# Performance work log

Hardware: AMD Instinct MI355X
Metric: run time of the kernel (lower is better)

## Reference

```python
"""One inference step (DEPTH=1 layer) of a hybrid decoder whose token mixing is split into
parallel head groups (Hymba-style): a stick-breaking attention group and a multi-scale
pooling group. Both read the same RMS-normalised input via ONE combined input projection,
and their outputs are concatenated into ONE output projection. A gated ConvFFN (causal
depthwise conv, width 3) is the channel mixer. 16 learned meta tokens are prepended to
prompt sequences.

Inputs:
  x_prompt    (BATCH, SEQ, D_MODEL)        new prompt sequences (own tokens at positions 16..SEQ+15)
  x_sample    (DEC_BATCH, DEC_SEQ, D_MODEL) new tokens at positions PAST_LEN..PAST_LEN+DEC_SEQ-1
  cache_k     (N_POOL, PAGE_SIZE, H_A, DH)  paged stick-breaking keys
  cache_v     (N_POOL, PAGE_SIZE, H_A, DH)  paged stick-breaking values
  state_pool  (DEC_BATCH, POOL_STATE, D_POOL)  last 15 pooling-mixer input rows
  state_conv  (DEC_BATCH, CONV_W-1, 2*D_FF)    last 2 up-projected ConvFFN rows
  page_table  (DEC_BATCH, N_PAGES) int32
  weights (see setup_inputs)

Output tuple:
  y_prompt          (BATCH, SEQ, D_MODEL)
  y_sample          (DEC_BATCH, DEC_SEQ, D_MODEL)
  k_prompt          (BATCH, SEQ+16, H_A, DH)   key rows of meta + prompt tokens
  v_prompt          (BATCH, SEQ+16, H_A, DH)
  pool_prompt       (BATCH, POOL_STATE, D_POOL)
  conv_prompt       (BATCH, CONV_W-1, 2*D_FF)
  k_sample          (DEC_BATCH, DEC_SEQ, H_A, DH)
  v_sample          (DEC_BATCH, DEC_SEQ, H_A, DH)
  pool_sample       (DEC_BATCH, POOL_STATE, D_POOL)
  conv_sample       (DEC_BATCH, CONV_W-1, 2*D_FF)
"""
import jax, jax.numpy as jnp
from jax import lax

D_MODEL = 1024
BATCH = 4
SEQ = 4096
DEPTH = 1
DEC_BATCH = 32
DEC_SEQ = 1
PAST_LEN = 8192
PAGE_SIZE = 128

N_META = 16
D_MIX = D_MODEL
D_ATTN = D_MIX // 2
H_A = 8
DH = D_ATTN // H_A
D_POOL = D_MIX - D_ATTN
POOL_WINDOWS = (2, 4, 8, 16)
POOL_GROUPS = len(POOL_WINDOWS)
POOL_CH = D_POOL // POOL_GROUPS
POOL_STATE = max(POOL_WINDOWS) - 1
D_FF = 2816
CONV_W = 3
Q_BLOCK = 128
EPS = 1e-6
ATTN_SCALE = DH ** -0.5
SB_BIAS_INIT = -7.0


def rmsnorm(x, g):
    xf = x.astype(jnp.float32)
    r = lax.rsqrt(jnp.mean(xf * xf, axis=-1, keepdims=True) + EPS)
    return (xf * r * g.astype(jnp.float32)).astype(x.dtype)


def stick_breaking(q, k, v, q_pos, k_pos, sb_bias):
    """q (B,Q,H,DH); k,v (B,S,H,DH); sb_bias (H,); strictly causal: key s visible to query t iff s < t.
    A[t,s] = sigmoid(z_ts) * prod_{s<j<t} (1 - sigmoid(z_tj)), in log space."""
    z = jnp.einsum('bqhd,bkhd->bhqk', q.astype(jnp.float32), k.astype(jnp.float32)) * ATTN_SCALE
    z = z + sb_bias.astype(jnp.float32)[None, :, None, None]
    valid = k_pos[None, :] < q_pos[:, None]
    neg = jnp.where(valid, -jax.nn.softplus(z), 0.0)
    suffix = lax.cumsum(neg, axis=3, reverse=True) - neg
    a = jnp.where(valid, jnp.exp(jax.nn.log_sigmoid(z) + suffix), 0.0)
    o = jnp.einsum('bhqk,bkhd->bqhd', a, v.astype(jnp.float32))
    return o.astype(q.dtype)


def multiscale_pool(u, p0, n_keep, pool_w, pool_scale):
    """u (B,L,D_POOL) with absolute positions p0..p0+L-1; trailing-window means
    (cumulative-sum form, divided by the number of available positions) minus the
    token, per-group linear map, per-channel scale. Returns last n_keep rows."""
    B, L, _ = u.shape
    uf = u.astype(jnp.float32).reshape(B, L, POOL_GROUPS, POOL_CH)
    csum = jnp.cumsum(uf, axis=1)
    pos = p0 + jnp.arange(L)
    diffs = []
    for g, w in enumerate(POOL_WINDOWS):
        c = csum[:, :, g]
        lagged = jnp.pad(c, ((0, 0), (w, 0), (0, 0)))[:, :L]
        cnt = jnp.minimum(w, pos + 1).astype(jnp.float32)
        diffs.append((c - lagged) / cnt[None, :, None] - uf[:, :, g])
    d = jnp.stack(diffs, axis=2)[:, L - n_keep:]
    out = jnp.einsum('blgc,gce->blge', d, pool_w.astype(jnp.float32)) * pool_scale.astype(jnp.float32)
    return out.reshape(B, n_keep, D_POOL).astype(u.dtype)


def project_mix(h, w_in):
    B, L, _ = h.shape
    p = h @ w_in
    q = p[..., :D_ATTN].reshape(B, L, H_A, DH)
    k = p[..., D_ATTN:2 * D_ATTN].reshape(B, L, H_A, DH)
    v = p[..., 2 * D_ATTN:3 * D_ATTN].reshape(B, L, H_A, DH)
    u = p[..., 3 * D_ATTN:]
    return q, k, v, u


def conv_ffn(h, prefix, w_up, conv_w, conv_b, w_down):
    """Gated MLP with causal depthwise conv (width 3) between up-projection and activation."""
    up = h @ w_up
    L = up.shape[1]
    ext = jnp.concatenate([prefix.astype(up.dtype), up], axis=1)
    c = conv_b + sum(conv_w[i] * ext[:, i:i + L] for i in range(CONV_W))
    gate, val = c[..., :D_FF], c[..., D_FF:]
    out = (jax.nn.silu(gate) * val) @ w_down
    return out, ext[:, L + 2 - (CONV_W - 1):]


def setup_inputs(seed: int = 0) -> dict:
    key = jax.random.key(seed)
    ks = jax.random.split(key, 24)
    n_pages = PAST_LEN // PAGE_SIZE
    n_used = DEC_BATCH * n_pages
    n_pool = n_used + n_used // 4
    f32 = jnp.float32
    nrm = lambda k, shape, s: jax.random.normal(k, shape, f32) * s
    perm = jax.random.permutation(ks[0], n_pool)[:n_used]
    page_table = perm.reshape(DEC_BATCH, n_pages).astype(jnp.int32)
    return {
        "x_prompt": nrm(ks[1], (BATCH, SEQ, D_MODEL), 1.0),
        "x_sample": nrm(ks[2], (DEC_BATCH, DEC_SEQ, D_MODEL), 1.0),
        "cache_k": nrm(ks[3], (n_pool, PAGE_SIZE, H_A, DH), 1.0),
        "cache_v": nrm(ks[4], (n_pool, PAGE_SIZE, H_A, DH), 1.0),
        "state_pool": nrm(ks[5], (DEC_BATCH, POOL_STATE, D_POOL), 1.0),
        "state_conv": nrm(ks[6], (DEC_BATCH, CONV_W - 1, 2 * D_FF), 1.0),
        "page_table": page_table,
        "meta_tokens": nrm(ks[7], (N_META, D_MODEL), 1.0),
        "norm_mix_g": 1.0 + nrm(ks[8], (D_MODEL,), 0.05),
        "w_in": nrm(ks[9], (D_MODEL, 3 * D_ATTN + D_POOL), D_MODEL ** -0.5),
        "sb_bias": SB_BIAS_INIT + nrm(ks[19], (H_A,), 0.1),
        "pool_w": nrm(ks[10], (POOL_GROUPS, POOL_CH, POOL_CH), POOL_CH ** -0.5),
        "pool_scale": 1.0 + nrm(ks[11], (POOL_GROUPS, POOL_CH), 0.1),
        "w_out": nrm(ks[12], (D_MIX, D_MODEL), D_MIX ** -0.5),
        "norm_ffn_g": 1.0 + nrm(ks[13], (D_MODEL,), 0.05),
        "w_up": nrm(ks[14], (D_MODEL, 2 * D_FF), D_MODEL ** -0.5),
        "conv_w": nrm(ks[15], (CONV_W, 2 * D_FF), CONV_W ** -0.5),
        "conv_b": nrm(ks[16], (2 * D_FF,), 0.02),
        "w_down": nrm(ks[17], (D_FF, D_MODEL), D_FF ** -0.5),
        "norm_final_g": 1.0 + nrm(ks[18], (D_MODEL,), 0.05),
    }


def reference(x_prompt, x_sample, cache_k, cache_v, state_pool, state_conv, page_table,
              meta_tokens, norm_mix_g, w_in, sb_bias, pool_w, pool_scale, w_out, norm_ffn_g,
              w_up, conv_w, conv_b, w_down, norm_final_g):
    B = x_prompt.shape[0]
    T = N_META + SEQ
    n_blocks = SEQ // Q_BLOCK

    meta = jnp.broadcast_to(meta_tokens.astype(x_prompt.dtype)[None], (B, N_META, D_MODEL))
    xp = jnp.concatenate([meta, x_prompt], axis=1)
    for _ in range(DEPTH):
        h = rmsnorm(xp, norm_mix_g)
        q, k, v, u = project_mix(h, w_in)
        k_prompt, v_prompt = k, v
        k_pos = jnp.arange(T)
        o_meta = stick_breaking(q[:, :N_META], k[:, :N_META], v[:, :N_META],
                                jnp.arange(N_META), jnp.arange(N_META), sb_bias)
        q_blk = q[:, N_META:].reshape(B, n_blocks, Q_BLOCK, H_A, DH).transpose(1, 0, 2, 3, 4)
        qpos_blk = (N_META + jnp.arange(SEQ)).reshape(n_blocks, Q_BLOCK)
        o_real = lax.map(lambda a: stick_breaking(a[0], k, v, a[1], k_pos, sb_bias), (q_blk, qpos_blk))
        o_real = o_real.transpose(1, 0, 2, 3, 4).reshape(B, SEQ, H_A, DH)
        o_attn = jnp.concatenate([o_meta, o_real], axis=1).reshape(B, T, D_ATTN)
        o_pool = multiscale_pool(u, 0, T, pool_w, pool_scale)
        pool_prompt = u[:, T - POOL_STATE:]
        xp = xp + jnp.concatenate([o_attn, o_pool], axis=-1) @ w_out
        h2 = rmsnorm(xp, norm_ffn_g)
        zero_prefix = jnp.zeros((B, CONV_W - 1, 2 * D_FF), xp.dtype)
        f, conv_prompt = conv_ffn(h2, zero_prefix, w_up, conv_w, conv_b, w_down)
        xp = xp + f
    y_prompt = rmsnorm(xp, norm_final_g)[:, N_META:]

    DB, L = x_sample.shape[0], x_sample.shape[1]
    xs = x_sample
    for _ in range(DEPTH):
        h = rmsnorm(xs, norm_mix_g)
        q, k_new, v_new, u_new = project_mix(h, w_in)
        k_sample, v_sample = k_new, v_new
        k_past = cache_k[page_table].reshape(DB, PAST_LEN, H_A, DH)
        v_past = cache_v[page_table].reshape(DB, PAST_LEN, H_A, DH)
        k_all = jnp.concatenate([k_past.astype(k_new.dtype), k_new], axis=1)
        v_all = jnp.concatenate([v_past.astype(v_new.dtype), v_new], axis=1)
        o_attn = stick_breaking(q, k_all, v_all, PAST_LEN + jnp.arange(L),
                                jnp.arange(PAST_LEN + L), sb_bias).reshape(DB, L, D_ATTN)
        u_ext = jnp.concatenate([state_pool.astype(u_new.dtype), u_new], axis=1)
        o_pool = multiscale_pool(u_ext, PAST_LEN - POOL_STATE, L, pool_w, pool_scale)
        pool_sample = u_ext[:, u_ext.shape[1] - POOL_STATE:]
        xs = xs + jnp.concatenate([o_attn, o_pool], axis=-1) @ w_out
        h2 = rmsnorm(xs, norm_ffn_g)
        f, conv_sample = conv_ffn(h2, state_conv, w_up, conv_w, conv_b, w_down)
        xs = xs + f
    y_sample = rmsnorm(xs, norm_final_g)

    return (y_prompt, y_sample, k_prompt, v_prompt, pool_prompt, conv_prompt,
            k_sample, v_sample, pool_sample, conv_sample)
```

## Files before the change

### kernel.hip

```cpp
#include <hip/hip_runtime.h>
#include <stdint.h>
#include <stdio.h>
namespace pg8 {
#define PG8_LAS __attribute__((address_space(3)))
typedef unsigned short bf16_t;
typedef short bf16x8 __attribute__((ext_vector_type(8)));
typedef float f32x4 __attribute__((ext_vector_type(4)));
typedef unsigned u32x4 __attribute__((ext_vector_type(4)));
constexpr int BM = 256, BK = 64, HALF = 128, HTB = HALF * BK * 2  , STAGE_BYTES = 8 * HTB, NXCD = 8, WGM = 8;

__host__ __device__ __forceinline__ int lds_byte(int r, int c) { const int st = (r >> 4) * 2 + (c >> 5), rr = r & 15, cc = c & 31, ob = rr * 64 + cc * 2; return st * 1024 + (ob ^ (((ob >> 9) & 1) << 5)); }
__host__ __device__ __forceinline__ void stage_rc(int b, int& R, int& C) { const int st = b / 1024, sb = b % 1024, swz = sb ^ (((sb >> 9) & 1) << 5); R = (st >> 1) * 16 + swz / 64; C = (st & 1) * 32 + (swz % 64) / 2; }
__host__ __device__ __forceinline__ int perm32(int rho) { const int n = rho >> 4, i = rho & 15; return 8 * (i >> 2) + 4 * n + (i & 3); }

struct Unit { int pm, pn; };
struct Gemm { const bf16_t* A; const bf16_t* Bt; int M, N, K; };

struct StaticOrder {
    int nM, nN, nwg, G, c;
    __host__ __device__ void init(int M, int N, int G_, int c_) { nM = M / BM; nN = N / BM; nwg = nM * nN; G = G_; c = c_; }
    __host__ __device__ bool next(int i, Unit& u) const {
        const long L = (long)i * G + c; if (L >= nwg) return false;
        int wgid = (int)L; { const int q = nwg / NXCD, r = nwg % NXCD, xcd = wgid % NXCD, off = wgid / NXCD; wgid = (xcd < r ? xcd * (q + 1) : r * (q + 1) + (xcd - r) * q) + off; }
        const int nig = WGM * nN, gid = wgid / nig, fm = gid * WGM, gsz = (nM - fm) < WGM ? (nM - fm) : WGM;
        u.pm = fm + ((wgid % nig) % gsz); u.pn = (wgid % nig) / gsz; return true;
    }
    __device__ __forceinline__ void a_ready(const Unit&) const {}
    __device__ __forceinline__ void done(const Unit&) const {}
};

typedef float f32x2 __attribute__((ext_vector_type(2)));
typedef __bf16 bf16x2v __attribute__((ext_vector_type(2)));
typedef unsigned u32x2 __attribute__((ext_vector_type(2)));
__device__ __forceinline__ unsigned cvt_pk_bf16(float lo, float hi) { f32x2 v = {lo, hi}; bf16x2v b = __builtin_convertvector(v, bf16x2v); return __builtin_bit_cast(unsigned, b); }
__device__ __forceinline__ u32x4 pack8(const f32x4 a, const f32x4 b) { u32x4 w; w.x = cvt_pk_bf16(a[0], a[1]); w.y = cvt_pk_bf16(a[2], a[3]); w.z = cvt_pk_bf16(b[0], b[1]); w.w = cvt_pk_bf16(b[2], b[3]); return w; }
__device__ __forceinline__ int perm16(int x) { return (x < 4 || x >= 12) ? x : (x < 8 ? x + 4 : x - 4); }

struct EpiIn {
    static constexpr bool PERM = true, AFTER_DRAIN = false;
    bf16_t* Q; bf16_t* Kb; bf16_t* VT; float* U; float* kout; float* vout; float* poolout; float qscale;
    __device__ __forceinline__ void operator()(const f32x4 (&acc)[2][2][4][2], const Unit& u, int wr, int wc, int fr, int fq) const {
        const int kind = u.pn >> 1;
        const int ccb = (u.pn & 1) * 256 + wc * 32 + 8 * fq;
#pragma unroll
        for (int ai = 0; ai < 2; ++ai)
#pragma unroll
            for (int m = 0; m < 4; ++m) {
                const int row = u.pm * BM + ai * HALF + wr * 64 + m * 16 + fr;
                const int b = row >> 12, t = row & 4095;
#pragma unroll
                for (int bj = 0; bj < 2; ++bj) {
                    const int cc = ccb + bj * HALF;
                    const f32x4 v0 = acc[ai][bj][m][0], v1 = acc[ai][bj][m][1];
                    if (kind == 0) {
                        *(u32x4*)(Q + (size_t)row * 512 + cc) = pack8(v0 * qscale, v1 * qscale);
                    } else if (kind == 3) {
                        float* up = U + (size_t)row * 512 + cc; *(f32x4*)up = v0; *(f32x4*)(up + 4) = v1;
                        if (t >= 4081) { float* po = poolout + ((size_t)(b * 15 + (t - 4081))) * 512 + cc; *(f32x4*)po = v0; *(f32x4*)(po + 4) = v1; }
                    } else {
                        const int head = cc >> 6, d0 = cc & 63;
                        float* o = (kind == 1 ? kout : vout) + ((size_t)(b * 4112 + 16 + t) * 8 + head) * 64 + d0;
                        *(f32x4*)o = v0; *(f32x4*)(o + 4) = v1;
                        if (kind == 1) {
                            *(u32x4*)(Kb + ((size_t)(b * 8 + head) * 4128 + 32 + t) * 64 + d0) = pack8(v0, v1);
                        } else {
                            const int J = 1 + (t >> 5), kl = t & 31, pos = (kl & 16) | perm16(kl & 15);
                            bf16_t* vp = VT + (((size_t)(b * 8 + head) * 129 + J) * 64 + d0) * 32 + pos;
                            const u32x4 w = pack8(v0, v1);
                            vp[0 * 32] = (bf16_t)(w.x & 0xffffu); vp[1 * 32] = (bf16_t)(w.x >> 16); vp[2 * 32] = (bf16_t)(w.y & 0xffffu); vp[3 * 32] = (bf16_t)(w.y >> 16);
                            vp[4 * 32] = (bf16_t)(w.z & 0xffffu); vp[5 * 32] = (bf16_t)(w.z >> 16); vp[6 * 32] = (bf16_t)(w.w & 0xffffu); vp[7 * 32] = (bf16_t)(w.w >> 16);
                        }
                    }
                }
            }
    }
};

struct EpiOut {
    static constexpr bool PERM = false, AFTER_DRAIN = false;
    const float* xres; float* x1f; bf16_t* x1b; float* stat;
    __device__ __forceinline__ void operator()(const f32x4 (&acc)[2][2][4][2], const Unit& u, int wr, int wc, int fr, int fq) const {
#pragma unroll
        for (int ai = 0; ai < 2; ++ai)
#pragma unroll
            for (int m = 0; m < 4; ++m) {
                const int row = u.pm * BM + ai * HALF + wr * 64 + m * 16 + fr;
                float ss = 0.f;
#pragma unroll
                for (int bj = 0; bj < 2; ++bj)
#pragma unroll
                    for (int n = 0; n < 2; ++n) {
                        const int col = u.pn * BM + bj * HALF + wc * 32 + n * 16 + 4 * fq;
                        const size_t off = (size_t)row * 1024 + col;
                        const f32x4 x = acc[ai][bj][m][n] + *(const f32x4*)(xres + off);
                        *(f32x4*)(x1f + off) = x;
                        u32x2 w; w.x = cvt_pk_bf16(x[0], x[1]); w.y = cvt_pk_bf16(x[2], x[3]);
                        *(u32x2*)(x1b + off) = w;
                        ss += (x[0] * x[0] + x[1] * x[1]) + (x[2] * x[2] + x[3] * x[3]);
                    }
                ss += __shfl_xor(ss, 16); ss += __shfl_xor(ss, 32);
                if (fq == 0) stat[(size_t)row * 16 + u.pn * 4 + wc] = ss;
            }
    }
};

__device__ __forceinline__ float row_rstd(const float* stat, int row) {
    const f32x4 a = *(const f32x4*)(stat + (size_t)row * 16), b = *(const f32x4*)(stat + (size_t)row * 16 + 4), c = *(const f32x4*)(stat + (size_t)row * 16 + 8), d = *(const f32x4*)(stat + (size_t)row * 16 + 12);
    const float s = (((a[0] + a[1]) + (a[2] + a[3])) + ((b[0] + b[1]) + (b[2] + b[3]))) + (((c[0] + c[1]) + (c[2] + c[3])) + ((d[0] + d[1]) + (d[2] + d[3])));
    return 1.0f / sqrtf(s * (1.0f / 1024.0f) + 1e-6f);
}

struct EpiUpRaw {
    static constexpr bool PERM = true, AFTER_DRAIN = false;
    bf16_t* UP; const float* stat; float* convp;
    __device__ __forceinline__ void operator()(const f32x4 (&acc)[2][2][4][2], const Unit& u, int wr, int wc, int fr, int fq) const {
#pragma unroll
        for (int ai = 0; ai < 2; ++ai)
#pragma unroll
            for (int m = 0; m < 4; ++m) {
                const int row = u.pm * BM + ai * HALF + wr * 64 + m * 16 + fr;
                const float rs = row_rstd(stat, row);
                const int b = row >> 12, t = row & 4095;
#pragma unroll
                for (int bj = 0; bj < 2; ++bj) {
                    const int pc = u.pn * BM + bj * HALF + wc * 32 + 8 * fq;
                    const f32x4 v0 = acc[ai][bj][m][0] * rs, v1 = acc[ai][bj][m][1] * rs;
                    *(u32x4*)(UP + (size_t)row * 5632 + pc) = pack8(v0, v1);
                    if (t >= 4094) { float* o = convp + ((size_t)(b * 2 + (t - 4094))) * 5632 + bj * 2816 + u.pn * 128 + wc * 32 + 8 * fq; *(f32x4*)o = v0; *(f32x4*)(o + 4) = v1; }
                }
            }
    }
};

struct EpiDown {
    static constexpr bool PERM = false, AFTER_DRAIN = false;
    const float* x1f; float* x2f; float* stat;
    __device__ __forceinline__ void operator()(const f32x4 (&acc)[2][2][4][2], const Unit& u, int wr, int wc, int fr, int fq) const {
#pragma unroll
        for (int ai = 0; ai < 2; ++ai)
#pragma unroll
            for (int m = 0; m < 4; ++m) {
                const int row = u.pm * BM + ai * HALF + wr * 64 + m * 16 + fr;
                float ss = 0.f;
#pragma unroll
                for (int bj = 0; bj < 2; ++bj)
#pragma unroll
                    for (int n = 0; n < 2; ++n) {
                        const int col = u.pn * BM + bj * HALF + wc * 32 + n * 16 + 4 * fq;
                        const size_t off = (size_t)row * 1024 + col;
                        const f32x4 x = acc[ai][bj][m][n] + *(const f32x4*)(x1f + off);
                        *(f32x4*)(x2f + off) = x;
                        ss += (x[0] * x[0] + x[1] * x[1]) + (x[2] * x[2] + x[3] * x[3]);
                    }
                ss += __shfl_xor(ss, 16); ss += __shfl_xor(ss, 32);
                if (fq == 0) stat[(size_t)row * 16 + u.pn * 4 + wc] = ss;
            }
    }
};

template <class Epi, class Sched, bool ALIGN_EPI = false, bool SP2 = false>
__device__ __forceinline__ void gemm_phase(PG8_LAS unsigned char* lds, const Gemm g, const Sched& S, const Epi& E) {
    int tid_ = threadIdx.x; asm volatile("" : "+v"(tid_));
    const int tid = tid_, wid = __builtin_amdgcn_readfirstlane(tid >> 6), lane = tid & 63, wr = wid >> 2, wc = wid & 3, fr = lane & 15, fq = lane >> 4;
    const int K = g.K, nt = K / BK;
    unsigned voffA[2], voffB[2];
#pragma unroll
    for (int i = 0; i < 2; ++i) { int R, C; stage_rc(tid * 16 + i * 8192, R, C); const int Rb = Epi::PERM ? ((R & ~31) + perm32(R & 31)) : R;
        voffA[i] = (unsigned)(R * K + C) * 2u; voffB[i] = (unsigned)(Rb * K + C) * 2u; }
    const size_t kstep = (size_t)(BK * 2);
    const size_t hstep = (size_t)HALF * K * 2;
    const size_t tstep = 2 * hstep;
    const unsigned ldsw = (unsigned)wid * 1024u;
    const int aoff = lds_byte(wr * 64 + fr, fq * 8), boff = lds_byte(wc * 32 + fr, fq * 8);
#define PG8_SA(b, h) (((b) * 2 + (h)) * HTB)
#define PG8_SB(b, h) ((4 + (b) * 2 + (h)) * HTB)
#define PG8_STAGE(bufoff, gbase, voff) do { _Pragma("unroll") for (int _i = 0; _i < 2; ++_i) \
        __builtin_amdgcn_global_load_lds((const unsigned*)((const char*)(gbase) + (voff)[_i]), (PG8_LAS unsigned*)(lds + (bufoff) + ldsw + _i * 8192), 16, 0, 0); } while (0)
#define PG8_LDA(dst, b, h) do { _Pragma("unroll") for (int m = 0; m < 4; ++m) _Pragma("unroll") for (int k = 0; k < 2; ++k) dst[m][k] = *(const PG8_LAS bf16x8*)(lds + PG8_SA(b, h) + aoff + m * 2048 + k * 1024); } while (0)
#define PG8_LDB(dst, b, h) do { _Pragma("unroll") for (int n = 0; n < 2; ++n) _Pragma("unroll") for (int k = 0; k < 2; ++k) dst[n][k] = *(const PG8_LAS bf16x8*)(lds + PG8_SB(b, h) + boff + n * 2048 + k * 1024); } while (0)
#define PG8_MMA(ai, bj, At, Bt) do { __builtin_amdgcn_s_setprio(1); _Pragma("unroll") for (int m = 0; m < 4; ++m) _Pragma("unroll") for (int n = 0; n < 2; ++n) _Pragma("unroll") for (int k = 0; k < 2; ++k) \
        acc[ai][bj][m][n] = __builtin_amdgcn_mfma_f32_16x16x32_bf16(Bt[n][k], At[m][k], acc[ai][bj][m][n], 0, 0, 0); __builtin_amdgcn_s_setprio(0); } while (0)
#define PG8_WAIT_V(n) asm volatile("s_waitcnt vmcnt(" #n ")" ::: "memory")
#define PG8_WAIT_L(n) asm volatile("s_waitcnt lgkmcnt(" #n ")" ::: "memory")
#define PG8_BAR __builtin_amdgcn_s_barrier()
#define PG8_SCHED __builtin_amdgcn_sched_barrier(0)
    Unit cur, nxt; int ui = 0;
    if (!S.next(0, cur)) return;
    f32x4 acc[2][2][4][2];
#pragma unroll
    for (int a = 0; a < 2; ++a)
#pragma unroll
        for (int b = 0; b < 2; ++b)
#pragma unroll
            for (int m = 0; m < 4; ++m)
#pragma unroll
                for (int n = 0; n < 2; ++n) acc[a][b][m][n] = (f32x4){0.f, 0.f, 0.f, 0.f};
    bf16x8 At[4][2], B0[2][2], B1[2][2];
    const char* cA = (const char*)g.A + (size_t)cur.pm * tstep; const char* cB = (const char*)g.Bt + (size_t)cur.pn * tstep;
    S.a_ready(cur);
    if constexpr (SP2) {
        PG8_STAGE(PG8_SB(0, 0), cB, voffB); PG8_STAGE(PG8_SB(0, 1), cB + hstep, voffB); PG8_STAGE(PG8_SA(0, 0), cA, voffA); PG8_STAGE(PG8_SA(0, 1), cA + hstep, voffA);
        if (wr == 1) PG8_BAR;
        PG8_WAIT_V(2); PG8_BAR;
        PG8_STAGE(PG8_SB(1, 0), cB + kstep, voffB); PG8_STAGE(PG8_SA(1, 0), cA + kstep, voffA); PG8_STAGE(PG8_SB(1, 1), cB + hstep + kstep, voffB);
        PG8_WAIT_V(6); PG8_BAR;
    } else {
        PG8_STAGE(PG8_SB(0, 0), cB, voffB); PG8_STAGE(PG8_SA(0, 0), cA, voffA); PG8_STAGE(PG8_SB(0, 1), cB + hstep, voffB); PG8_STAGE(PG8_SA(0, 1), cA + hstep, voffA);
        if (wr == 1) PG8_BAR;
        PG8_WAIT_V(4); PG8_BAR;
        PG8_STAGE(PG8_SB(1, 0), cB + kstep, voffB); PG8_STAGE(PG8_SA(1, 0), cA + kstep, voffA); PG8_STAGE(PG8_SB(1, 1), cB + hstep + kstep, voffB);
        PG8_WAIT_V(6); PG8_BAR;
    }
    for (;;) {
        const bool has_next = S.next(ui + 1, nxt);
        const char* nA = has_next ? (const char*)g.A + (size_t)nxt.pm * tstep : cA; const char* nB = has_next ? (const char*)g.Bt + (size_t)nxt.pn * tstep : cB;
        for (int t = 0; t < nt; t += 2) {
            const bool last = (t == nt - 2);
            const char* a1 = cA + (size_t)(t + 1) * kstep;
            const char* a2 = last ? nA : cA + (size_t)(t + 2) * kstep; const char* b2 = last ? nB : cB + (size_t)(t + 2) * kstep;
            const char* a3 = a2 + kstep; const char* b3 = b2 + kstep;
            if (last && has_next) S.a_ready(nxt);
            if constexpr (SP2) {
            PG8_LDB(B0, 0, 0); PG8_LDB(B1, 0, 1); PG8_SCHED; PG8_LDA(At, 0, 0); PG8_STAGE(PG8_SA(1, 1), a1 + hstep, voffA);
            PG8_WAIT_V(8); PG8_WAIT_L(0); PG8_BAR; PG8_MMA(0, 0, At, B0); PG8_MMA(0, 1, At, B1); PG8_BAR; PG8_SCHED;
            PG8_LDA(At, 0, 1); PG8_STAGE(PG8_SB(0, 0), b2, voffB); PG8_STAGE(PG8_SB(0, 1), b2 + hstep, voffB); PG8_STAGE(PG8_SA(0, 0), a2, voffA);
            PG8_WAIT_V(8); PG8_WAIT_L(0); PG8_BAR; PG8_MMA(1, 0, At, B0); PG8_MMA(1, 1, At, B1); PG8_BAR; PG8_SCHED;
            PG8_LDB(B0, 1, 0); PG8_LDB(B1, 1, 1); PG8_SCHED; PG8_LDA(At, 1, 0); PG8_STAGE(PG8_SA(0, 1), a2 + hstep, voffA);
            PG8_WAIT_V(8); PG8_WAIT_L(0); PG8_BAR; PG8_MMA(0, 0, At, B0); PG8_MMA(0, 1, At, B1); PG8_BAR; PG8_SCHED;
            PG8_LDA(At, 1, 1); PG8_STAGE(PG8_SB(1, 0), b3, voffB); PG8_STAGE(PG8_SB(1, 1), b3 + hstep, voffB); PG8_STAGE(PG8_SA(1, 0), a3, voffA);
            PG8_WAIT_V(8); PG8_WAIT_L(0); PG8_BAR; PG8_MMA(1, 0, At, B0); PG8_MMA(1, 1, At, B1); PG8_BAR; PG8_SCHED;
            } else {
            PG8_LDB(B0, 0, 0); PG8_SCHED; PG8_LDA(At, 0, 0); PG8_STAGE(PG8_SA(1, 1), a1 + hstep, voffA);
            PG8_WAIT_L(8); PG8_BAR; PG8_WAIT_L(0); PG8_MMA(0, 0, At, B0); PG8_BAR; PG8_SCHED;
            PG8_LDB(B1, 0, 1); PG8_STAGE(PG8_SB(0, 0), b2, voffB);
            PG8_BAR; PG8_WAIT_L(0); PG8_MMA(0, 1, At, B1); PG8_BAR;
            PG8_LDA(At, 0, 1); PG8_STAGE(PG8_SA(0, 0), a2, voffA);
            PG8_BAR; PG8_WAIT_L(0); PG8_MMA(1, 0, At, B0); PG8_BAR; PG8_SCHED;
            PG8_STAGE(PG8_SB(0, 1), b2 + hstep, voffB);
            PG8_WAIT_V(6); PG8_BAR; PG8_MMA(1, 1, At, B1); PG8_BAR;
            PG8_LDB(B0, 1, 0); PG8_SCHED; PG8_LDA(At, 1, 0); PG8_STAGE(PG8_SA(0, 1), a2 + hstep, voffA);
            PG8_WAIT_L(8); PG8_BAR; PG8_WAIT_L(0); PG8_MMA(0, 0, At, B0); PG8_BAR; PG8_SCHED;
            PG8_LDB(B1, 1, 1); PG8_STAGE(PG8_SB(1, 0), b3, voffB);
            PG8_BAR; PG8_WAIT_L(0); PG8_MMA(0, 1, At, B1); PG8_BAR;
            PG8_LDA(At, 1, 1); PG8_STAGE(PG8_SA(1, 0), a3, voffA);
            PG8_BAR; PG8_WAIT_L(0); PG8_MMA(1, 0, At, B0); PG8_BAR; PG8_SCHED;
            PG8_STAGE(PG8_SB(1, 1), b3 + hstep, voffB);
            PG8_WAIT_V(6); PG8_BAR; PG8_MMA(1, 1, At, B1); PG8_BAR;
            }
        }
        if constexpr (ALIGN_EPI) { if (wr == 0) PG8_BAR; }
        if constexpr (!Epi::AFTER_DRAIN) { E(acc, cur, wr, wc, fr, fq); S.done(cur); }
        if (!has_next) break;
#pragma unroll
        for (int a = 0; a < 2; ++a)
#pragma unroll
            for (int b = 0; b < 2; ++b)
#pragma unroll
                for (int m = 0; m < 4; ++m)
#pragma unroll
                    for (int n = 0; n < 2; ++n) acc[a][b][m][n] = (f32x4){0.f, 0.f, 0.f, 0.f};
        cur = nxt; cA = nA; cB = nB; ++ui;
        if constexpr (ALIGN_EPI) { if (wr == 1) PG8_BAR; }
    }
    PG8_WAIT_V(0);
    if constexpr (!ALIGN_EPI) { if (wr == 0) PG8_BAR; }
    PG8_BAR;
    if constexpr (Epi::AFTER_DRAIN) { E.fused(acc, cur, wr, wc, fr, fq, lds, wid, lane); S.done(cur); }
#undef PG8_SA
#undef PG8_SB
#undef PG8_STAGE
#undef PG8_LDA
#undef PG8_LDB
#undef PG8_MMA
#undef PG8_WAIT_V
#undef PG8_WAIT_L
#undef PG8_BAR
#undef PG8_SCHED
}
}

constexpr int DM = 1024, NB = 4, SEQ = 4096, NMETA = 16, TT = SEQ + NMETA;
constexpr int DBATCH = 32, NPAGES = 64;
constexpr int DFF = 2816, DUP = 2 * DFF;
constexpr int MREAL = NB * SEQ;
constexpr int ROW_META = MREAL;
constexpr int ROW_SAMP = MREAL + 16;
constexpr int NROWS = MREAL + 48;
constexpr int KSTREAM = 32 + SEQ;
constexpr int NKT = KSTREAM / 32;
constexpr float LOG2E = 1.4426950408889634f;
constexpr float QSCALE = 0.125f * LOG2E;
constexpr int NWAVES = 8;

constexpr size_t MiB = 1u << 20;
constexpr size_t WS_CTL = 0, CTL_ZERO_BYTES = 1 * MiB;
constexpr size_t WS_WIN = 2 * MiB, WS_WOUT = 6 * MiB, WS_WUP = 8 * MiB, WS_WDN = 19 * MiB, WS_WPOOL = 25 * MiB;
constexpr size_t WS_QS = 26 * MiB, WS_PT = 26 * MiB + 128 * 1024, WS_ST1S = 26 * MiB + 256 * 1024, WS_ST2S = 26 * MiB + 320 * 1024, WS_PO = 27 * MiB;
constexpr size_t WS_ST1 = 28 * MiB, WS_ST2 = 30 * MiB;
constexpr size_t WS_H = 32 * MiB, WS_Q = 65 * MiB, WS_K = 82 * MiB, WS_VT = 99 * MiB, WS_U = 116 * MiB, WS_MIX = 149 * MiB;
constexpr size_t WS_X1F = 182 * MiB, WS_X1B = 247 * MiB, WS_G = 280 * MiB, WS_X2F = 369 * MiB, WS_UP = 434 * MiB, WS_END = 612 * MiB;
constexpr int CW_BAR = 4096;

constexpr size_t O_YP = 0, O_YS = O_YP + (size_t)NB * SEQ * DM, O_KP = O_YS + (size_t)DBATCH * DM, O_VP = O_KP + (size_t)NB * TT * 512, O_POOLP = O_VP + (size_t)NB * TT * 512,
                 O_CONVP = O_POOLP + (size_t)NB * 15 * 512, O_KS = O_CONVP + (size_t)NB * 2 * DUP, O_VS = O_KS + (size_t)DBATCH * 512, O_POOLS = O_VS + (size_t)DBATCH * 512,
                 O_CONVS = O_POOLS + (size_t)DBATCH * 15 * 512, O_END = O_CONVS + (size_t)DBATCH * 2 * DUP;

constexpr int RING_OFF = 0, RING_BYTES = 131072;
constexpr int LDSCTL_OFF = RING_BYTES, MISC_OFF = LDSCTL_OFF + 320;
constexpr int LDS_BYTES = 147456;

#define GAS __attribute__((address_space(1)))
#define LAS __attribute__((address_space(3)))
typedef unsigned short bf16;
typedef float f32x4 __attribute__((ext_vector_type(4)));
typedef float f32x2 __attribute__((ext_vector_type(2)));
typedef float f32x16 __attribute__((ext_vector_type(16)));
typedef short bf16x8 __attribute__((ext_vector_type(8)));
typedef unsigned u32x4 __attribute__((ext_vector_type(4)));
typedef unsigned u32x2 __attribute__((ext_vector_type(2)));
#define LDS_WAIT() asm volatile("s_waitcnt lgkmcnt(0)" ::: "memory")
using pg8::cvt_pk_bf16; using pg8::pack8; using pg8::perm16;
__device__ __forceinline__ float bf2f(unsigned short h) { return __uint_as_float((unsigned)h << 16); }
__device__ __forceinline__ unsigned short f2bf(float f) { return (unsigned short)(cvt_pk_bf16(f, 0.f) & 0xffffu); }

#define XB_TMO      128
#define XB_XCNT(j)  (256  + 64 * (j))
#define XB_XSUB(j)  (1280 + 64 * (j))
#define XB_XGEN(j)  (2304 + 64 * (j))
#define XB_TOP      3328
#define XB_TOPGEN   3392
#define XCD_BAR_WORDS 3456
#define XB_SPIN_CAP (1u << 18)

__device__ __forceinline__ unsigned xb_ld(unsigned* p)              { return __hip_atomic_load(p, __ATOMIC_RELAXED, __HIP_MEMORY_SCOPE_AGENT); }
__device__ __forceinline__ unsigned xb_add(unsigned* p, unsigned v) { return __hip_atomic_fetch_add(p, v, __ATOMIC_RELAXED, __HIP_MEMORY_SCOPE_AGENT); }
__device__ __forceinline__ unsigned xb_xcc_id() { return (unsigned)__builtin_amdgcn_s_getreg((3 << 11) | 20) & 0xFu; }
#define XB_SPIN(cond, bar) do { unsigned _sp = 0; while (cond) { __builtin_amdgcn_s_sleep(1); \
    if ((++_sp & 255u) == 0u) { if (xb_ld(&(bar)[XB_TMO])) break; if (_sp > XB_SPIN_CAP) { atomicAdd(&(bar)[XB_TMO], 1u); break; } } } } while (0)

struct XcdBarrier {
    unsigned* bar; unsigned x;
    volatile LAS unsigned* st;
};

__device__ __forceinline__ XcdBarrier xcd_barrier_post(unsigned* bar, volatile LAS unsigned* st) {
    XcdBarrier b; b.bar = bar; b.x = xb_xcc_id(); b.st = st;
    if (threadIdx.x == 0) (void)xb_add(&bar[XB_XCNT(b.x)], 1u);
    return b;
}
__device__ __forceinline__ void xcd_barrier_complete(unsigned* bar, unsigned x, unsigned& nloc, unsigned& nx) {
    const unsigned G = gridDim.x * gridDim.y * gridDim.z;
    unsigned sum, cnt, mine, sp = 0u;
    for (;;) {
        sum = 0u; cnt = 0u; mine = 0u;
#pragma unroll
        for (unsigned j = 0; j < 16; ++j) { const unsigned c = xb_ld(&bar[XB_XCNT(j)]); sum += c; cnt += (c > 0u) ? 1u : 0u; mine = (j == x) ? c : mine; }
        if (sum == G) break;
        __builtin_amdgcn_s_sleep(1);
        if ((++sp & 255u) == 0u) { if (xb_ld(&bar[XB_TMO])) break; if (sp > XB_SPIN_CAP) { atomicAdd(&bar[XB_TMO], 1u); break; } }
    }
    nloc = mine > 0u ? mine : 1u; nx = cnt > 0u ? cnt : 1u;
}

__device__ __forceinline__ void xcd_barrier(const XcdBarrier& b) {
    asm volatile("s_waitcnt vmcnt(0)" ::: "memory");
    __syncthreads();
    if (threadIdx.x == 0) {
        unsigned* bar = b.bar;
        __builtin_amdgcn_s_waitcnt(0);
        unsigned nloc = b.st[0], nx = b.st[1];
        if (nloc == 0u) { xcd_barrier_complete(bar, b.x, nloc, nx); b.st[0] = nloc; b.st[1] = nx; }
        const unsigned old = xb_add(&bar[XB_XSUB(b.x)], 1u);
        const unsigned gen = old / nloc;
        if (old + 1u == (gen + 1u) * nloc) {
            __builtin_amdgcn_fence(__ATOMIC_RELEASE, "agent");
            asm volatile("s_waitcnt vmcnt(0)" ::: "memory");
            const unsigned og = xb_add(&bar[XB_TOP], 1u);
            const unsigned tg = og / nx;
            if (og + 1u == (tg + 1u) * nx) xb_add(&bar[XB_TOPGEN], 1u);
            else XB_SPIN(xb_ld(&bar[XB_TOPGEN]) == tg, bar);
            __builtin_amdgcn_fence(__ATOMIC_ACQUIRE, "agent");
            xb_add(&bar[XB_XGEN(b.x)], 1u);
            asm volatile("s_waitcnt vmcnt(0)" ::: "memory");
        } else {
            XB_SPIN(xb_ld(&bar[XB_XGEN(b.x)]) == gen, bar);
            __builtin_amdgcn_fence(__ATOMIC_ACQUIRE, "agent");
            asm volatile("s_waitcnt vmcnt(0)" ::: "memory");
        }
    }
    __syncthreads();
}

struct Frame {
    LAS unsigned char* lds;
    volatile LAS unsigned* MISC;
    int tid, lane, wave, vcu, G;
};
__device__ __forceinline__ float wave_sum(float v) {
#pragma unroll
    for (int o = 1; o < 64; o <<= 1) v += __shfl_xor(v, o);
    return v;
}

__device__ __forceinline__ void p0_transpose_item(const float* W, int N, bf16* WT, int pitch, int out_row0, const float* kscale, const float* nscale, LAS float* scr, int k0, int n0, int lane) {
#pragma unroll 8
    for (int i = 0; i < 32; ++i) { const int kk = 2 * i + (lane >> 5), n = lane & 31; float v = W[(size_t)(k0 + kk) * N + n0 + n];
        if (kscale) v *= kscale[k0 + kk]; if (nscale) v *= nscale[n0 + n]; scr[kk * 33 + n] = v; }
    LDS_WAIT(); asm volatile("" ::: "memory");
    const int c = lane & 7;
#pragma unroll
    for (int j = 0; j < 4; ++j) { const int n = (lane >> 3) + 8 * j; const LAS float* s = scr + (8 * c) * 33 + n;
        u32x4 o; o.x = cvt_pk_bf16(s[0 * 33], s[1 * 33]); o.y = cvt_pk_bf16(s[2 * 33], s[3 * 33]); o.z = cvt_pk_bf16(s[4 * 33], s[5 * 33]); o.w = cvt_pk_bf16(s[6 * 33], s[7 * 33]);
        *(u32x4*)(WT + (size_t)(out_row0 + n) * pitch + k0 + 8 * c) = o; }
    LDS_WAIT(); asm volatile("" ::: "memory");
}
__device__ __forceinline__ void rms_row_to_bf16(const float* xrow, const float* gain, bf16* orow, int lane) {
    const f32x4* xr = (const f32x4*)xrow + lane; const f32x4* gr = (const f32x4*)gain + lane;
    f32x4 v[4]; float s = 0.f;
#pragma unroll
    for (int j = 0; j < 4; ++j) { v[j] = xr[64 * j]; s += (v[j].x * v[j].x + v[j].y * v[j].y) + (v[j].z * v[j].z + v[j].w * v[j].w); }
    const float rstd = 1.0f / sqrtf(wave_sum(s) * (1.f / 1024.f) + 1e-6f);
    u32x2* o8 = (u32x2*)orow + lane;
#pragma unroll
    for (int j = 0; j < 4; ++j) { const f32x4 g = gr[64 * j]; u32x2 w; w.x = cvt_pk_bf16(v[j].x * rstd * g.x, v[j].y * rstd * g.y); w.y = cvt_pk_bf16(v[j].z * rstd * g.z, v[j].w * rstd * g.w); o8[64 * j] = w; }
}
struct P0Args { const float *xp, *xs, *meta, *gmix, *win, *wout, *wup, *wdn, *gffn, *poolw, *pools, *spool, *sconv; bf16 *WIN, *WOUT, *WUP, *WDN, *WPOOL, *H, *Kb, *VT; float* out; };
__device__ __forceinline__ void p0_prologue(const Frame& F, const P0Args& a) {
    LAS float* scr = (LAS float*)(F.lds + RING_OFF + F.wave * 16384);
    const int gw = F.vcu * NWAVES + F.wave, NGW = F.G * NWAVES;
    constexpr int I_IN = 16 * 64, I_OUT = 16 * 32, I_UP = 16 * 176, I_DN = 44 * 32, I_POOL = 4 * 8;
    constexpr int NITEMS = I_IN + I_OUT + I_UP + I_DN + I_POOL;
    for (int it = gw; it < NITEMS; it += NGW) {
        int r = it;
        if (r < I_IN) { const int kb = r / 64, nb = r % 64; p0_transpose_item(a.win, 2048, a.WIN, 1024, 32 * nb, nullptr, nullptr, scr, 64 * kb, 32 * nb, F.lane); continue; } r -= I_IN;
        if (r < I_OUT) { const int kb = r / 32, nb = r % 32; p0_transpose_item(a.wout, 1024, a.WOUT, 1024, 32 * nb, nullptr, nullptr, scr, 64 * kb, 32 * nb, F.lane); continue; } r -= I_OUT;
        if (r < I_UP) { const int kb = r / 176, nb = r % 176; const int ch = 32 * nb, bj = ch / DFF, cc = ch % DFF;
            p0_transpose_item(a.wup, DUP, a.WUP, 1024, (cc / 128) * 256 + bj * 128 + (cc % 128), a.gffn, nullptr, scr, 64 * kb, 32 * nb, F.lane); continue; } r -= I_UP;
        if (r < I_DN) { const int kb = r / 32, nb = r % 32; p0_transpose_item(a.wdn, 1024, a.WDN, DFF, 32 * nb, nullptr, nullptr, scr, 64 * kb, 32 * nb, F.lane); continue; } r -= I_DN;
        { const int g = r / 8, q = r % 8, kb = q / 4, nb = q % 4; p0_transpose_item(a.poolw + (size_t)g * 128 * 128, 128, a.WPOOL + (size_t)g * 128 * 128, 128, 32 * nb, nullptr, a.pools + g * 128, scr, 64 * kb, 32 * nb, F.lane); }
    }
    for (int m = gw; m < NROWS; m += NGW) {
        const float* src = m < ROW_META ? a.xp + (size_t)m * DM : (m < ROW_SAMP ? a.meta + (size_t)(m - ROW_META) * DM : a.xs + (size_t)(m - ROW_SAMP) * DM);
        rms_row_to_bf16(src, a.gmix, a.H + (size_t)m * DM, F.lane);
    }
    const int gt = F.vcu * 512 + F.tid, NGT = F.G * 512;
    const u32x4 z4 = {0u, 0u, 0u, 0u};
    for (int i = gt; i < 4096; i += NGT) {
        { const int bh = i >> 7, q = i & 127; *(u32x4*)(a.Kb + (size_t)bh * KSTREAM * 64 + q * 8) = z4; }
        { const int bh = i >> 7, q = i & 127, d = q >> 1, hlf = q & 1; *(u32x4*)(a.VT + ((size_t)bh * NKT * 64 + d) * 32 + hlf * 8) = z4; }
    }
    for (int i = gt; i < DBATCH * 14 * 512; i += NGT) { const int s = i / (14 * 512), r = i % (14 * 512); a.out[O_POOLS + (size_t)s * 15 * 512 + r] = a.spool[(size_t)s * 15 * 512 + 512 + r]; }
    for (int i = gt; i < DBATCH * DUP; i += NGT) { const int s = i / DUP, c = i % DUP; a.out[O_CONVS + (size_t)s * 2 * DUP + c] = a.sconv[(size_t)s * 2 * DUP + DUP + c]; }
}

template <int NT>
__device__ __forceinline__ void small_gemm48(const Frame& F, const bf16* A, int lda, const bf16* Bt, int K, const int (&rb)[NT]) {
    const int fr = F.lane & 15, fq = F.lane >> 4;
    const int ksl = K / 8, k0 = F.wave * ksl;
    f32x4 acc[3][NT];
#pragma unroll
    for (int rt = 0; rt < 3; ++rt)
#pragma unroll
        for (int j = 0; j < NT; ++j) acc[rt][j] = (f32x4){0.f, 0.f, 0.f, 0.f};
    for (int ks = 0; ks < ksl; ks += 32) {
        const int kk = k0 + ks + 8 * fq;
        bf16x8 af[3], bfr[NT];
#pragma unroll
        for (int rt = 0; rt < 3; ++rt) af[rt] = *(const bf16x8*)(A + (size_t)(16 * rt + fr) * lda + kk);
#pragma unroll
        for (int j = 0; j < NT; ++j) bfr[j] = *(const bf16x8*)(Bt + (size_t)(rb[j] + fr) * K + kk);
#pragma unroll
        for (int rt = 0; rt < 3; ++rt)
#pragma unroll
            for (int j = 0; j < NT; ++j) acc[rt][j] = __builtin_amdgcn_mfma_f32_16x16x32_bf16(af[rt], bfr[j], acc[rt][j], 0, 0, 0);
    }
    LAS float* P = (LAS float*)(F.lds + RING_OFF);
    LAS float* T = (LAS float*)(F.lds + RING_OFF + 65536);
    constexpr int W = 16 * NT;
    __syncthreads();
#pragma unroll
    for (int rt = 0; rt < 3; ++rt)
#pragma unroll
        for (int j = 0; j < NT; ++j)
#pragma unroll
            for (int e = 0; e < 4; ++e) P[(F.wave * 48 + 16 * rt + 4 * fq + e) * W + 16 * j + fr] = acc[rt][j][e];
    __syncthreads();
    for (int idx = F.tid; idx < 48 * W; idx += 512) { float s = 0.f;
#pragma unroll
        for (int w = 0; w < 8; ++w) s += P[w * 48 * W + idx];
        T[idx] = s; }
    __syncthreads();
}

__device__ __forceinline__ bf16x8 pack8v(const f32x16& x, int s) {
    u32x4 p; p.x = cvt_pk_bf16(x[8 * s + 0], x[8 * s + 1]); p.y = cvt_pk_bf16(x[8 * s + 2], x[8 * s + 3]); p.z = cvt_pk_bf16(x[8 * s + 4], x[8 * s + 5]); p.w = cvt_pk_bf16(x[8 * s + 6], x[8 * s + 7]);
    return __builtin_bit_cast(bf16x8, p);
}
#define MFMA32(a, b, c) __builtin_amdgcn_mfma_f32_32x32x16_bf16((a), (b), (c), 0, 0, 0)
__device__ __forceinline__ void attn_block(const Frame& F, const bf16* Q, const bf16* Kb, const bf16* VT, bf16* Mix, float c0, int b, int h, int J0, int nq) {
    const int tid = F.tid, lane = F.lane, wave = F.wave;
    const int r32 = lane & 31, hi = lane >> 5;
    const int J = J0 + wave; const bool act = wave < nq;
    const int bh = b * 8 + h;
    const int pr = 32 * J + r32;
    const int qrow = (pr >= 32) ? (b * SEQ + pr - 32) : (ROW_META + (pr & 15));
    bf16x8 qf[4];
#pragma unroll
    for (int s = 0; s < 4; ++s) qf[s] = *(const bf16x8*)(Q + (size_t)(act ? qrow : 0) * 512 + h * 64 + 16 * s + 8 * hi);
    bf16x8 uf[2], ones;
#pragma unroll
    for (int ks = 0; ks < 2; ++ks)
#pragma unroll
        for (int j = 0; j < 8; ++j) uf[ks][j] = ((16 * ks + 8 * (j >> 2) + 4 * hi + (j & 3)) >= r32) ? (short)0x3F80 : (short)0;
#pragma unroll
    for (int j = 0; j < 8; ++j) ones[j] = (short)0x3F80;
    f32x16 c0v, tot, o0, o1;
#pragma unroll
    for (int i = 0; i < 16; ++i) { c0v[i] = c0; tot[i] = 0.f; o0[i] = 0.f; o1[i] = 0.f; }
    const int jtop = J0 + nq - 1;
    int ldst; const char* src;
    if (tid < 256) { const int row = tid >> 3, ch = tid & 7; ldst = row * 128 + ((ch ^ (row & 7)) << 4); src = (const char*)(Kb + (size_t)bh * KSTREAM * 64) + tid * 16; }
    else { const int t2 = tid - 256, d = t2 >> 2, ch = t2 & 3; ldst = 4096 + d * 64 + ((ch ^ ((d >> 2) & 3)) << 4); src = (const char*)(VT + (size_t)bh * NKT * 2048) + t2 * 16; }
    u32x4 stage = *(const u32x4*)(src + (size_t)jtop * 4096);
    int cur = 0;
    for (int jt = jtop; jt >= 0; --jt) {
        *(LAS u32x4*)(F.lds + RING_OFF + cur * 8192 + ldst) = stage;
        __syncthreads();
        if (jt > 0) stage = *(const u32x4*)(src + (size_t)(jt - 1) * 4096);
        if (act && jt <= J) {
            const LAS unsigned char* kb = F.lds + RING_OFF + cur * 8192;
            const LAS unsigned char* vb = kb + 4096;
            f32x16 z = c0v;
#pragma unroll
            for (int ks = 0; ks < 4; ++ks) { const bf16x8 a = *(const LAS bf16x8*)(kb + r32 * 128 + (((2 * ks + hi) ^ (r32 & 7)) << 4)); z = MFMA32(a, qf[ks], z); }
            const int lim_hi = (jt == J) ? r32 : 32, lim_lo = (jt == 0) ? 16 : 0;
            f32x16 sp;
#pragma unroll
            for (int i = 0; i < 16; ++i) { const int kr = (i & 3) + 8 * (i >> 2) + 4 * hi; const float e = __builtin_amdgcn_exp2f(z[i]); const float l = __builtin_amdgcn_logf(1.0f + e);
                sp[i] = (kr < lim_hi && kr >= lim_lo) ? l : 0.f; }
            const bf16x8 sp0 = pack8v(sp, 0), sp1 = pack8v(sp, 1);
            f32x16 cum = MFMA32(uf[0], sp0, tot); cum = MFMA32(uf[1], sp1, cum);
            tot = MFMA32(ones, sp0, tot); tot = MFMA32(ones, sp1, tot);
            f32x16 av;
#pragma unroll
            for (int i = 0; i < 16; ++i) { const int kr = (i & 3) + 8 * (i >> 2) + 4 * hi; const float p = __builtin_amdgcn_exp2f(z[i] - cum[i]); av[i] = (kr < lim_hi && kr >= lim_lo) ? p : 0.f; }
            const bf16x8 a0 = pack8v(av, 0), a1 = pack8v(av, 1);
            { const int d = r32;      const bf16x8 v0 = *(const LAS bf16x8*)(vb + d * 64 + (((0 + hi) ^ ((d >> 2) & 3)) << 4)), v1 = *(const LAS bf16x8*)(vb + d * 64 + (((2 + hi) ^ ((d >> 2) & 3)) << 4)); o0 = MFMA32(v0, a0, o0); o0 = MFMA32(v1, a1, o0); }
            { const int d = 32 + r32; const bf16x8 v0 = *(const LAS bf16x8*)(vb + d * 64 + (((0 + hi) ^ ((d >> 2) & 3)) << 4)), v1 = *(const LAS bf16x8*)(vb + d * 64 + (((2 + hi) ^ ((d >> 2) & 3)) << 4)); o1 = MFMA32(v0, a0, o1); o1 = MFMA32(v1, a1, o1); }
        }
        cur ^= 1;
    }
    if (act && (J >= 1 || (b == 0 && r32 >= 16))) {
        bf16* ob = Mix + (size_t)qrow * 1024 + h * 64;
#pragma unroll
        for (int g = 0; g < 4; ++g) {
            u32x2 w0; w0.x = cvt_pk_bf16(o0[4 * g], o0[4 * g + 1]); w0.y = cvt_pk_bf16(o0[4 * g + 2], o0[4 * g + 3]); *(u32x2*)(ob + 8 * g + 4 * hi) = w0;
            u32x2 w1; w1.x = cvt_pk_bf16(o1[4 * g], o1[4 * g + 1]); w1.y = cvt_pk_bf16(o1[4 * g + 2], o1[4 * g + 3]); *(u32x2*)(ob + 32 + 8 * g + 4 * hi) = w1;
        }
    }
    __syncthreads();
}

template <int W>
__device__ __forceinline__ void pool_rows(const float* U, int b, int t0, int col, LAS bf16* dT, int lane) {
    f32x2 ring[W]; f32x2 S = {0.f, 0.f};
#pragma unroll
    for (int i = 0; i < W; ++i) ring[i] = (f32x2){0.f, 0.f};
#pragma unroll
    for (int j = -(W - 1); j < 32; ++j) {
        const int tt = t0 + j;
        const int srow = tt >= 0 ? b * SEQ + tt : ROW_META + 16 + tt;
        const f32x2 v = *(const f32x2*)(U + (size_t)srow * 512 + col);
        const int slot = (j + W - 1) % W;
        S = S + (v - ring[slot]); ring[slot] = v;
        if (j >= 0) { const f32x2 d = S * (1.0f / W) - v; *(LAS unsigned*)(dT + j * 136 + 2 * lane) = cvt_pk_bf16(d.x, d.y); }
    }
}
__device__ __forceinline__ void pool_unit(const Frame& F, const float* U, const bf16* WPOOL, bf16* Mix, int pm, int g) {
    const int lane = F.lane, fr = lane & 15, fq = lane >> 4;
    LAS bf16* dT = (LAS bf16*)(F.lds + RING_OFF + F.wave * 8704);
    const int row0 = pm * 256 + F.wave * 32, b = row0 >> 12, t0 = row0 & 4095, col = 128 * g + 2 * lane;
    if (g == 0) pool_rows<2>(U, b, t0, col, dT, lane); else if (g == 1) pool_rows<4>(U, b, t0, col, dT, lane); else if (g == 2) pool_rows<8>(U, b, t0, col, dT, lane); else pool_rows<16>(U, b, t0, col, dT, lane);
    LDS_WAIT(); asm volatile("" ::: "memory");
    bf16x8 af[2][4];
#pragma unroll
    for (int rt = 0; rt < 2; ++rt)
#pragma unroll
        for (int ks = 0; ks < 4; ++ks) af[rt][ks] = *(const LAS bf16x8*)(dT + (16 * rt + fr) * 136 + 32 * ks + 8 * fq);
    const bf16* wp = WPOOL + (size_t)g * 128 * 128;
#pragma unroll 2
    for (int ct = 0; ct < 8; ++ct) {
        bf16x8 bfr[4];
#pragma unroll
        for (int ks = 0; ks < 4; ++ks) bfr[ks] = *(const bf16x8*)(wp + (size_t)(16 * ct + fr) * 128 + 32 * ks + 8 * fq);
#pragma unroll
        for (int rt = 0; rt < 2; ++rt) {
            f32x4 acc = {0.f, 0.f, 0.f, 0.f};
#pragma unroll
            for (int ks = 0; ks < 4; ++ks) acc = __builtin_amdgcn_mfma_f32_16x16x32_bf16(bfr[ks], af[rt][ks], acc, 0, 0, 0);
            u32x2 w; w.x = cvt_pk_bf16(acc[0], acc[1]); w.y = cvt_pk_bf16(acc[2], acc[3]);
            *(u32x2*)(Mix + (size_t)(row0 + 16 * rt + fr) * 1024 + 512 + 128 * g + 16 * ct + 4 * fq) = w;
        }
    }
    LDS_WAIT(); asm volatile("" ::: "memory");
}

template <int CTRL> __device__ __forceinline__ float dppf(float x) { return __builtin_bit_cast(float, __builtin_amdgcn_mov_dpp(__builtin_bit_cast(int, x), CTRL, 0xf, 0xf, true)); }
__device__ __forceinline__ float readlane_f(float x, int l) { return __builtin_bit_cast(float, __builtin_amdgcn_readlane(__builtin_bit_cast(int, x), l)); }
__device__ __forceinline__ float row16_sum(float x) {
    x += dppf<0xB1>(x); x += dppf<0x4E>(x); x += dppf<0x141>(x); x += dppf<0x128>(x); return x;
}
__device__ __forceinline__ void decode_item(const float* QS, const float* ck, const float* cv, const int* ptab, float* PO, float* PT, float c0, int b, int pg, int h, int lane) {
    const int c = lane & 15, g = lane >> 4;
    const f32x4 q = *(const f32x4*)(QS + b * 512 + h * 64 + 4 * c);
    float carry = 0.f; f32x4 oacc = {0.f, 0.f, 0.f, 0.f};
    for (int pi = 3; pi >= 0; --pi) {
        const int page = ptab[b * NPAGES + 4 * pg + pi];
        const size_t base = (((size_t)page * 128 + 32 * g) * 8 + h) * 64 + 4 * c;
        const float* kb = ck + base; const float* vb = cv + base;
        float S = 0.f; f32x4 acc = {0.f, 0.f, 0.f, 0.f};
#pragma unroll 8
        for (int i = 31; i >= 0; --i) {
            const f32x4 kv = __builtin_nontemporal_load((const f32x4*)(kb + i * 512));
            const f32x4 vv = __builtin_nontemporal_load((const f32x4*)(vb + i * 512));
            float d = (kv.x * q.x + kv.y * q.y) + (kv.z * q.z + kv.w * q.w);
            d = row16_sum(d);
            const float z = d + c0, e = __builtin_amdgcn_exp2f(z), sp = __builtin_amdgcn_logf(1.0f + e);
            S += sp;
            const float a = __builtin_amdgcn_exp2f(z - S);
            acc = acc + vv * a;
        }
        const float t0 = readlane_f(S, 0), t1 = readlane_f(S, 16), t2 = readlane_f(S, 32), t3 = readlane_f(S, 48);
        const float corr = carry + (g < 3 ? t3 : 0.f) + (g < 2 ? t2 : 0.f) + (g < 1 ? t1 : 0.f);
        oacc = oacc + acc * __builtin_amdgcn_exp2f(-corr);
        carry += (t0 + t1) + (t2 + t3);
    }
#pragma unroll
    for (int k = 0; k < 4; ++k) { float v = oacc[k]; v += __shfl_xor(v, 16); v += __shfl_xor(v, 32); oacc[k] = v; }
    const int it = b * 16 + pg;
    if (g == 0) *(f32x4*)(PO + ((size_t)it * 8 + h) * 64 + 4 * c) = oacc;
    if (lane == 0) PT[it * 8 + h] = carry;
}

__device__ __forceinline__ void side_pool(const Frame& F, const float* U, const float* spool, const bf16* WPOOL, bf16* Mix) {
    LAS bf16* dS = (LAS bf16*)(F.lds + RING_OFF);
    for (int idx = F.tid; idx < 48 * 256; idx += 512) {
        const int r = idx >> 8, col = 2 * (idx & 255), g = col >> 7, W = 2 << g;
        f32x2 s = {0.f, 0.f}, cur; float inv;
        if (r < 16) { const int cnt = (r + 1) < W ? (r + 1) : W; cur = *(const f32x2*)(U + (size_t)(ROW_META + r) * 512 + col);
            for (int i = 0; i < cnt; ++i) s = s + *(const f32x2*)(U + (size_t)(ROW_META + r - i) * 512 + col);
            inv = 1.0f / (float)cnt; }
        else { const int sm = r - 16; cur = *(const f32x2*)(U + (size_t)(ROW_SAMP + sm) * 512 + col); s = cur;
            for (int i = 1; i < W; ++i) s = s + *(const f32x2*)(spool + ((size_t)sm * 15 + (15 - i)) * 512 + col);
            inv = 1.0f / (float)W; }
        const f32x2 d = s * inv - cur;
        *(LAS unsigned*)(dS + r * 520 + col) = cvt_pk_bf16(d.x, d.y);
    }
    __syncthreads();
    const int fr = F.lane & 15, fq = F.lane >> 4;
    for (int p = F.wave; p < 96; p += 8) {
        const int rt = p / 32, ct = p % 32, g = ct >> 3;
        f32x4 acc = {0.f, 0.f, 0.f, 0.f};
#pragma unroll
        for (int ks = 0; ks < 4; ++ks) {
            const bf16x8 a = *(const LAS bf16x8*)(dS + (16 * rt + fr) * 520 + 128 * g + 32 * ks + 8 * fq);
            const bf16x8 bq = *(const bf16x8*)(WPOOL + ((size_t)g * 128 + 16 * (ct & 7) + fr) * 128 + 32 * ks + 8 * fq);
            acc = __builtin_amdgcn_mfma_f32_16x16x32_bf16(bq, a, acc, 0, 0, 0);
        }
        u32x2 w; w.x = cvt_pk_bf16(acc[0], acc[1]); w.y = cvt_pk_bf16(acc[2], acc[3]);
        *(u32x2*)(Mix + (size_t)(ROW_META + 16 * rt + fr) * 1024 + 512 + 16 * ct + 4 * fq) = w;
    }
    __syncthreads();
}

struct Args { const void* in[20]; float* out; unsigned char* ws; };
__device__ __forceinline__ float silu_f(float x) { return x * __builtin_amdgcn_rcpf(1.0f + __builtin_amdgcn_exp2f(-x * LOG2E)); }

__global__ void __launch_bounds__(NWAVES * 64, 2) hymba_fwd(Args args) {
    extern __shared__ __attribute__((aligned(16))) unsigned char lds[];
    Frame F;
    F.lds = (LAS unsigned char*)lds;
    F.MISC = (volatile LAS unsigned*)(F.lds + MISC_OFF);
    F.tid = threadIdx.x; F.lane = F.tid & 63; F.wave = __builtin_amdgcn_readfirstlane(F.tid >> 6);
    F.G = gridDim.x; { const int bx = blockIdx.x; F.vcu = (F.G % 8 == 0) ? (bx % 8) * (F.G / 8) + bx / 8 : bx; }
    typedef __attribute__((address_space(4))) const Args CArgs;
    CArgs* const KA = (CArgs*)__builtin_amdgcn_kernarg_segment_ptr();
#define PHASE_PTRS() CArgs* A_ = KA; asm volatile("" : "+s"(A_)); unsigned char* const ws = A_->ws; float* const out = A_->out; (void)ws; (void)out
#define INP(T, i) ((const T*)A_->in[i])
#define x_prompt INP(float, 0)
#define x_sample INP(float, 1)
#define cache_k INP(float, 2)
#define cache_v INP(float, 3)
#define state_pool INP(float, 4)
#define state_conv INP(float, 5)
#define page_table INP(int, 6)
#define meta_tokens INP(float, 7)
#define norm_mix_g INP(float, 8)
#define w_in INP(float, 9)
#define sb_bias INP(float, 10)
#define pool_w INP(float, 11)
#define pool_scale INP(float, 12)
#define w_out INP(float, 13)
#define norm_ffn_g INP(float, 14)
#define w_up INP(float, 15)
#define conv_w INP(float, 16)
#define conv_b INP(float, 17)
#define w_down INP(float, 18)
#define norm_final_g INP(float, 19)
#define WIN ((bf16*)(ws + WS_WIN))
#define WOUT ((bf16*)(ws + WS_WOUT))
#define WUP ((bf16*)(ws + WS_WUP))
#define WDN ((bf16*)(ws + WS_WDN))
#define WPOOL ((bf16*)(ws + WS_WPOOL))
#define QS ((float*)(ws + WS_QS))
#define PT ((float*)(ws + WS_PT))
#define ST1S ((float*)(ws + WS_ST1S))
#define ST2S ((float*)(ws + WS_ST2S))
#define PO ((float*)(ws + WS_PO))
#define ST1 ((float*)(ws + WS_ST1))
#define ST2 ((float*)(ws + WS_ST2))
#define Hb ((bf16*)(ws + WS_H))
#define Qb ((bf16*)(ws + WS_Q))
#define Kb ((bf16*)(ws + WS_K))
#define VT ((bf16*)(ws + WS_VT))
#define Ub ((float*)(ws + WS_U))
#define Mix ((bf16*)(ws + WS_MIX))
#define X1F ((float*)(ws + WS_X1F))
#define X1B ((bf16*)(ws + WS_X1B))
#define Gb ((bf16*)(ws + WS_G))
#define X2F ((float*)(ws + WS_X2F))
#define UPb ((bf16*)(ws + WS_UP))

    for (int u = F.tid; u < (LDS_BYTES - LDSCTL_OFF) / 4; u += NWAVES * 64) ((LAS unsigned*)(F.lds + LDSCTL_OFF))[u] = 0u;
    __syncthreads();
    XcdBarrier bar; { PHASE_PTRS(); bar = xcd_barrier_post((unsigned*)(ws + WS_CTL) + CW_BAR, F.MISC + 8); }
    LAS float* T = (LAS float*)(F.lds + RING_OFF + 65536);

    { PHASE_PTRS();
    {
        P0Args a{x_prompt, x_sample, meta_tokens, norm_mix_g, w_in, w_out, w_up, w_down, norm_ffn_g, pool_w, pool_scale, state_pool, state_conv, WIN, WOUT, WUP, WDN, WPOOL, Hb, Kb, VT, out};
        p0_prologue(F, a);
    }
    }
    xcd_barrier(bar);

    { PHASE_PTRS();
    for (int it = blockIdx.x; it < 128; it += F.G) {
        const int rb[1] = {16 * it};
        small_gemm48<1>(F, Hb + (size_t)ROW_META * DM, DM, WIN, DM, rb);
        const int kind = it >> 5;
        for (int idx = F.tid; idx < 768; idx += 512) {
            const int r = idx >> 4, c = idx & 15, cc = (16 * it + c) & 511, head = cc >> 6, d = cc & 63; const float v = T[idx];
            if (r < 16) {
                if (kind == 0) Qb[(size_t)(ROW_META + r) * 512 + cc] = f2bf(v * QSCALE);
                else if (kind == 3) Ub[(size_t)(ROW_META + r) * 512 + cc] = v;
                else {
                    const bf16 hv = f2bf(v);
#pragma unroll
                    for (int b = 0; b < NB; ++b) {
                        out[(kind == 1 ? O_KP : O_VP) + ((size_t)(b * TT + r) * 8 + head) * 64 + d] = v;
                        if (kind == 1) Kb[((size_t)(b * 8 + head) * KSTREAM + 16 + r) * 64 + d] = hv;
                        else VT[(((size_t)(b * 8 + head) * NKT + 0) * 64 + d) * 32 + 16 + perm16(r)] = hv;
                    }
                }
            } else {
                const int s = r - 16;
                if (kind == 0) QS[s * 512 + cc] = v * QSCALE;
                else if (kind == 1) out[O_KS + s * 512 + cc] = v;
                else if (kind == 2) out[O_VS + s * 512 + cc] = v;
                else { Ub[(size_t)(ROW_SAMP + s) * 512 + cc] = v; out[O_POOLS + ((size_t)s * 15 + 14) * 512 + cc] = v; }
            }
        }
    }
    __syncthreads();
    {
        pg8::Gemm g{Hb, WIN, MREAL, 2048, DM}; pg8::StaticOrder S; S.init(MREAL, 2048, F.G, (int)blockIdx.x);
        pg8::EpiIn E{Qb, Kb, VT, Ub, out + O_KP, out + O_VP, out + O_POOLP, QSCALE};
        pg8::gemm_phase<pg8::EpiIn, pg8::StaticOrder, true, true>(F.lds + RING_OFF, g, S, E);
    }
    }
    xcd_barrier(bar);

    { PHASE_PTRS();
    {
        const int st = F.vcu >> 3, p = F.vcu & 7, b = st >> 3, h = st & 7;
        const float c0 = sb_bias[h] * LOG2E;
        attn_block(F, Qb, Kb, VT, Mix, c0, b, h, 8 * (15 - p) + 1, 8);
        attn_block(F, Qb, Kb, VT, Mix, c0, b, h, 8 * p + 1, 8);
        if (p == 0 && b == 0) attn_block(F, Qb, Kb, VT, Mix, c0, b, h, 0, 1);
    }
    pool_unit(F, Ub, WPOOL, Mix, F.vcu >> 2, F.vcu & 3);
    __syncthreads();
    for (int it = F.vcu; it < 512; it += F.G)
        decode_item(QS, cache_k, cache_v, page_table, PO, PT, sb_bias[F.wave] * LOG2E, it >> 4, it & 15, F.wave, F.lane);
    }
    xcd_barrier(bar);

    { PHASE_PTRS();
    {
        const int gw = F.vcu * NWAVES + F.wave;
        if (gw < 256) { const int b = gw >> 3, h = gw & 7; float run = 0.f, o = 0.f;
            for (int pg = 15; pg >= 0; --pg) { const int it = b * 16 + pg; o += __builtin_amdgcn_exp2f(-run) * PO[((size_t)it * 8 + h) * 64 + F.lane]; run += PT[it * 8 + h]; }
            Mix[(size_t)(ROW_SAMP + b) * 1024 + h * 64 + F.lane] = f2bf(o); }
        if (F.vcu == F.G - 1) side_pool(F, Ub, state_pool, WPOOL, Mix);
    }
    }
    xcd_barrier(bar);

    { PHASE_PTRS();
    for (int it = blockIdx.x; it < 64; it += F.G) {
        const int rb[1] = {16 * it};
        small_gemm48<1>(F, Mix + (size_t)ROW_META * 1024, 1024, WOUT, DM, rb);
        for (int idx = F.tid; idx < 768; idx += 512) {
            const int r = idx >> 4, c = idx & 15, col = 16 * it + c;
            const float x = T[idx] + (r < 16 ? meta_tokens[(size_t)r * DM + col] : x_sample[(size_t)(r - 16) * DM + col]);
            X1F[(size_t)(ROW_META + r) * DM + col] = x; X1B[(size_t)(ROW_META + r) * DM + col] = f2bf(x); T[idx] = x * x;
        }
        __syncthreads();
        if (F.tid < 48) { float s = 0.f;
#pragma unroll
            for (int c = 0; c < 16; ++c) s += T[F.tid * 16 + c];
            ST1S[F.tid * 64 + it] = s; }
    }
    __syncthreads();
    {
        pg8::Gemm g{Mix, WOUT, MREAL, DM, DM}; pg8::StaticOrder S; S.init(MREAL, DM, F.G, (int)blockIdx.x);
        pg8::EpiOut E{x_prompt, X1F, X1B, ST1};
        pg8::gemm_phase<pg8::EpiOut, pg8::StaticOrder, false, true>(F.lds + RING_OFF, g, S, E);
    }
    }
    xcd_barrier(bar);

    { PHASE_PTRS();
    {
        LAS float* rr = (LAS float*)(F.lds + RING_OFF + 65536 + 8192);
        for (int it = blockIdx.x; it < 352; it += F.G) {
            const int rb[1] = {16 * it};
            small_gemm48<1>(F, X1B + (size_t)ROW_META * DM, DM, WUP, DM, rb);
            if (F.tid < 48) { float s = 0.f; for (int i = 0; i < 64; ++i) s += ST1S[F.tid * 64 + i]; rr[F.tid] = 1.0f / sqrtf(s * (1.f / 1024.f) + 1e-6f); }
            __syncthreads();
            for (int idx = F.tid; idx < 768; idx += 512) {
                const int r = idx >> 4, c = idx & 15, pc = 16 * it + c; const float v = T[idx] * rr[r];
                UPb[(size_t)(ROW_META + r) * DUP + pc] = f2bf(v);
                if (r >= 16) { const int ch = ((pc >> 7) & 1) * DFF + (pc >> 8) * 128 + (pc & 127); out[O_CONVS + ((size_t)(r - 16) * 2 + 1) * DUP + ch] = v; }
            }
        }
    }
    __syncthreads();
    {
        pg8::Gemm g{X1B, WUP, MREAL, DUP, DM}; pg8::StaticOrder S; S.init(MREAL, DUP, F.G, (int)blockIdx.x);
        pg8::EpiUpRaw E{UPb, ST1, out + O_CONVP};
        pg8::gemm_phase<pg8::EpiUpRaw, pg8::StaticOrder, true, true>(F.lds + RING_OFF, g, S, E);
    }
    }
    xcd_barrier(bar);

    { PHASE_PTRS();
    {
        const long NIT = (long)NROWS * 352;
        for (long w = (long)F.vcu * 512 + F.tid; w < NIT; w += (long)F.G * 512) {
            const int row = (int)(w / 352), c8 = (int)(w % 352), c = 8 * c8, pcg = (c >> 7) * 256 + (c & 127);
            float xg[3][8], xv[3][8];
            { const u32x4 a = *(const u32x4*)(UPb + (size_t)row * DUP + pcg), bq = *(const u32x4*)(UPb + (size_t)row * DUP + pcg + 128);
#pragma unroll
              for (int e = 0; e < 4; ++e) { xg[2][2 * e] = __uint_as_float(a[e] << 16); xg[2][2 * e + 1] = __uint_as_float(a[e] & 0xffff0000u); xv[2][2 * e] = __uint_as_float(bq[e] << 16); xv[2][2 * e + 1] = __uint_as_float(bq[e] & 0xffff0000u); } }
            if (row >= ROW_SAMP) {
                const int s = row - ROW_SAMP;
#pragma unroll
                for (int k = 0; k < 2; ++k) { const float* sg = state_conv + ((size_t)s * 2 + k) * DUP + c;
#pragma unroll
                    for (int e = 0; e < 8; ++e) { xg[k][e] = sg[e]; xv[k][e] = sg[DFF + e]; } }
            } else {
                int p1, p2;
                if (row >= ROW_META) { const int m = row - ROW_META; p1 = m >= 1 ? row - 1 : -1; p2 = m >= 2 ? row - 2 : -1; }
                else { const int t = row & 4095; p1 = t >= 1 ? row - 1 : ROW_META + 15; p2 = t >= 2 ? row - 2 : (t == 1 ? ROW_META + 15 : ROW_META + 14); }
#pragma unroll
                for (int k = 0; k < 2; ++k) { const int pr = k == 0 ? p2 : p1;
                    if (pr >= 0) { const u32x4 a = *(const u32x4*)(UPb + (size_t)pr * DUP + pcg), bq = *(const u32x4*)(UPb + (size_t)pr * DUP + pcg + 128);
#pragma unroll
                        for (int e = 0; e < 4; ++e) { xg[k][2 * e] = __uint_as_float(a[e] << 16); xg[k][2 * e + 1] = __uint_as_float(a[e] & 0xffff0000u); xv[k][2 * e] = __uint_as_float(bq[e] << 16); xv[k][2 * e + 1] = __uint_as_float(bq[e] & 0xffff0000u); } }
                    else {
#pragma unroll
                        for (int e = 0; e < 8; ++e) { xg[k][e] = 0.f; xv[k][e] = 0.f; } } }
            }
            float gg[8];
#pragma unroll
            for (int e = 0; e < 8; ++e) {
                const float cg = conv_b[c + e] + conv_w[c + e] * xg[0][e] + conv_w[DUP + c + e] * xg[1][e] + conv_w[2 * DUP + c + e] * xg[2][e];
                const float cv = conv_b[DFF + c + e] + conv_w[DFF + c + e] * xv[0][e] + conv_w[DUP + DFF + c + e] * xv[1][e] + conv_w[2 * DUP + DFF + c + e] * xv[2][e];
                gg[e] = silu_f(cg) * cv;
            }
            u32x4 o; o.x = cvt_pk_bf16(gg[0], gg[1]); o.y = cvt_pk_bf16(gg[2], gg[3]); o.z = cvt_pk_bf16(gg[4], gg[5]); o.w = cvt_pk_bf16(gg[6], gg[7]);
            *(u32x4*)(Gb + (size_t)row * DFF + c) = o;
        }
    }
    }
    xcd_barrier(bar);

    { PHASE_PTRS();
    for (int it = blockIdx.x; it < 64; it += F.G) {
        const int rb[1] = {16 * it};
        small_gemm48<1>(F, Gb + (size_t)ROW_META * DFF, DFF, WDN, DFF, rb);
        for (int idx = F.tid; idx < 768; idx += 512) {
            const int r = idx >> 4, c = idx & 15, col = 16 * it + c;
            const float x = T[idx] + X1F[(size_t)(ROW_META + r) * DM + col];
            X2F[(size_t)(ROW_META + r) * DM + col] = x; T[idx] = x * x;
        }
        __syncthreads();
        if (F.tid < 48) { float s = 0.f;
#pragma unroll
            for (int c = 0; c < 16; ++c) s += T[F.tid * 16 + c];
            ST2S[F.tid * 64 + it] = s; }
    }
    __syncthreads();
    {
        pg8::Gemm g{Gb, WDN, MREAL, DM, DFF}; pg8::StaticOrder S; S.init(MREAL, DM, F.G, (int)blockIdx.x);
        pg8::EpiDown E{X1F, X2F, ST2};
        pg8::gemm_phase<pg8::EpiDown, pg8::StaticOrder, false, true>(F.lds + RING_OFF, g, S, E);
    }
    }
    xcd_barrier(bar);

    { PHASE_PTRS();
    {
        const int gw = F.vcu * NWAVES + F.wave, NGW = F.G * NWAVES;
        for (int m = gw; m < MREAL + DBATCH; m += NGW) {
            float rs; const float* xr; float* yo;
            if (m < MREAL) { rs = pg8::row_rstd(ST2, m); xr = X2F + (size_t)m * DM; yo = out + O_YP + (size_t)m * DM; }
            else { const int s = m - MREAL; float t = ST2S[(16 + s) * 64 + F.lane]; t = wave_sum(t); rs = 1.0f / sqrtf(t * (1.f / 1024.f) + 1e-6f); xr = X2F + (size_t)(ROW_SAMP + s) * DM; yo = out + O_YS + (size_t)s * DM; }
#pragma unroll
            for (int j = 0; j < 4; ++j) { const f32x4 x = ((const f32x4*)xr)[F.lane + 64 * j], g = ((const f32x4*)norm_final_g)[F.lane + 64 * j]; ((f32x4*)yo)[F.lane + 64 * j] = x * rs * g; }
        }
    }
    }
}

extern "C" void kernel_launch(void* const* d_in, const int* in_sizes, int n_in, void* d_out, int out_size, void* d_ws, size_t ws_size, hipStream_t stream) {
    static int grid = 0;
    if (grid == 0) {
        if (n_in != 20 || ws_size < WS_END) { fprintf(stderr, "kernel_launch: unexpected shapes (n_in %d, out %d, ws %zu); nothing launched\n", n_in, out_size, ws_size); grid = -1; return; }
        int dev = 0, cus = 0, per_cu = 0;
        if (hipGetDevice(&dev) != hipSuccess || hipDeviceGetAttribute(&cus, hipDeviceAttributeMultiprocessorCount, dev) != hipSuccess) { grid = -1; return; }
        if (hipFuncSetAttribute((const void*)hymba_fwd, hipFuncAttributeMaxDynamicSharedMemorySize, LDS_BYTES) != hipSuccess) { fprintf(stderr, "kernel_launch: hipFuncSetAttribute failed\n"); grid = -1; return; }
        if (hipOccupancyMaxActiveBlocksPerMultiprocessor(&per_cu, (const void*)hymba_fwd, NWAVES * 64, LDS_BYTES) != hipSuccess || per_cu < 1)
            fprintf(stderr, "kernel_launch: note: occupancy query reports %d workgroups per CU\n", per_cu);
        (void)hipGetLastError();
        grid = cus;
        if (grid != 256) fprintf(stderr, "kernel_launch: note: %d CUs (built for 256)\n", grid);
    }
    if (grid < 0) return;
    if (hipMemsetAsync((char*)d_ws + WS_CTL, 0, CTL_ZERO_BYTES, stream) != hipSuccess) return;
    Args a{};
    for (int i = 0; i < 20; ++i) a.in[i] = d_in[i];
    a.out = (float*)d_out; a.ws = (unsigned char*)d_ws;
    hipLaunchKernelGGL(hymba_fwd, dim3(grid), dim3(NWAVES * 64), LDS_BYTES, stream, a);
}
```

Before: 1.189 ms.

## Fuse ConvFFN conv+gate into up-proj epilogue, pipeline attention loads, rebalance decode

The up-projection GEMM epilogue now computes the causal width-3 depthwise conv, SiLU gate and product in place. It reaches the two preceding rows via DPP lane shifts and an LDS exchange for tile-boundary rows. This removes the bf16 UP intermediate, a full elementwise phase and one grid barrier. Tile-boundary rows are patched with small fp32 buffers at the start of the down-projection phase. Separately, the stick-breaking attention loop is restructured into a 4-deep ring filled by direct global-to-LDS loads, with software pipelining of QK and AV across tiles. Decode items are also split across even and odd CUs before and after the prompt attention, and the meta/sample small GEMM is fused with the conv. These changes add complexity and boundary-case correctness risk.

```diff
diff --git a/kernel.hip b/kernel.hip
--- a/kernel.hip
+++ b/kernel.hip
@@ -110,25 +110,81 @@
     return 1.0f / sqrtf(s * (1.0f / 1024.0f) + 1e-6f);
 }
 
-struct EpiUpRaw {
+template <int CTRL> __device__ __forceinline__ float dpp_mov(float x) { return __builtin_bit_cast(float, __builtin_amdgcn_update_dpp(0, __builtin_bit_cast(int, x), CTRL, 0xf, 0xf, true)); }
+template <int CTRL> __device__ __forceinline__ float dpp_upd(float old, float x) { return __builtin_bit_cast(float, __builtin_amdgcn_update_dpp(__builtin_bit_cast(int, old), __builtin_bit_cast(int, x), CTRL, 0xf, 0xf, false)); }
+__device__ __forceinline__ float silu_f(float x) { return x * __builtin_amdgcn_rcpf(1.0f + __builtin_amdgcn_exp2f(-1.4426950408889634f * x)); }
+struct EpiUpConv {
     static constexpr bool PERM = true, AFTER_DRAIN = false;
-    bf16_t* UP; const float* stat; float* convp;
+    bf16_t* G; const float* stat; float* convp; const float* cw; const float* cb; float* FB; float* HB; PG8_LAS float* X;
     __device__ __forceinline__ void operator()(const f32x4 (&acc)[2][2][4][2], const Unit& u, int wr, int wc, int fr, int fq) const {
+        const int cl = wc * 32 + 8 * fq;
+        PG8_LAS float* RS2 = X + 2048;
+        { const int tid = (wr * 4 + wc) * 64 + fq * 16 + fr, r = tid & 255, hf = tid >> 8;
+          const f32x4 a = *(const f32x4*)(stat + (size_t)(u.pm * BM + r) * 16 + 8 * hf), b = *(const f32x4*)(stat + (size_t)(u.pm * BM + r) * 16 + 8 * hf + 4);
+          RS2[hf * 256 + r] = ((a[0] + a[1]) + (a[2] + a[3])) + ((b[0] + b[1]) + (b[2] + b[3])); }
+        if (fr >= 14) {
+#pragma unroll
+            for (int ai = 0; ai < 2; ++ai)
+#pragma unroll
+                for (int bj = 0; bj < 2; ++bj)
+#pragma unroll
+                    for (int n = 0; n < 2; ++n) *(PG8_LAS f32x4*)(X + ((2 * ai + wr) * 2 + (fr - 14)) * 256 + bj * HALF + cl + 4 * n) = acc[ai][bj][3][n];
+        }
+        asm volatile("s_waitcnt lgkmcnt(0)" ::: "memory"); __builtin_amdgcn_s_barrier(); asm volatile("" ::: "memory");
+        float rs[2][4];
 #pragma unroll
         for (int ai = 0; ai < 2; ++ai)
 #pragma unroll
-            for (int m = 0; m < 4; ++m) {
-                const int row = u.pm * BM + ai * HALF + wr * 64 + m * 16 + fr;
-                const float rs = row_rstd(stat, row);
-                const int b = row >> 12, t = row & 4095;
-#pragma unroll
-                for (int bj = 0; bj < 2; ++bj) {
-                    const int pc = u.pn * BM + bj * HALF + wc * 32 + 8 * fq;
-                    const f32x4 v0 = acc[ai][bj][m][0] * rs, v1 = acc[ai][bj][m][1] * rs;
-                    *(u32x4*)(UP + (size_t)row * 5632 + pc) = pack8(v0, v1);
-                    if (t >= 4094) { float* o = convp + ((size_t)(b * 2 + (t - 4094))) * 5632 + bj * 2816 + u.pn * 128 + wc * 32 + 8 * fq; *(f32x4*)o = v0; *(f32x4*)(o + 4) = v1; }
+            for (int m = 0; m < 4; ++m) { const int r = ai * HALF + wr * 64 + m * 16 + fr; rs[ai][m] = 1.0f / sqrtf((RS2[r] + RS2[256 + r]) * (1.0f / 1024.0f) + 1e-6f); }
+        if (fr >= 14 && wr == 1) {
+#pragma unroll
+            for (int bj = 0; bj < 2; ++bj)
+#pragma unroll
+                for (int n = 0; n < 2; ++n) {
+                    const f32x4 v = acc[1][bj][3][n] * rs[1][3];
+                    *(f32x4*)(HB + ((size_t)u.pm * 2 + (fr - 14)) * 5632 + u.pn * BM + bj * HALF + cl + 4 * n) = v;
+                    if ((u.pm & 15) == 15) *(f32x4*)(convp + ((size_t)(u.pm >> 4) * 2 + (fr - 14)) * 5632 + bj * 2816 + u.pn * 128 + cl + 4 * n) = v;
+                }
+        }
+        if (fr < 2 && wr == 0) {
+#pragma unroll
+            for (int bj = 0; bj < 2; ++bj)
+#pragma unroll
+                for (int n = 0; n < 2; ++n) *(f32x4*)(FB + ((size_t)u.pm * 2 + fr) * 5632 + u.pn * BM + bj * HALF + cl + 4 * n) = acc[0][bj][0][n] * rs[0][0];
+        }
+        asm volatile("" ::: "memory");
+#pragma unroll
+        for (int n = 0; n < 2; ++n) {
+            const int chg = u.pn * 128 + cl + 4 * n;
+            const f32x4 bg = *(const f32x4*)(cb + chg), bv = *(const f32x4*)(cb + 2816 + chg);
+            const f32x4 g0 = *(const f32x4*)(cw + chg), g1 = *(const f32x4*)(cw + 5632 + chg), g2 = *(const f32x4*)(cw + 2 * 5632 + chg);
+            const f32x4 v0 = *(const f32x4*)(cw + 2816 + chg), v1 = *(const f32x4*)(cw + 5632 + 2816 + chg), v2 = *(const f32x4*)(cw + 2 * 5632 + 2816 + chg);
+#pragma unroll
+            for (int ai = 0; ai < 2; ++ai) {
+                const int ch = 2 * ai + wr;
+                f32x4 pg = {0.f, 0.f, 0.f, 0.f}, pv = {0.f, 0.f, 0.f, 0.f};
+                if (ch > 0 && fr >= 14) { const float rp = 1.0f / sqrtf((RS2[64 * ch - 16 + fr] + RS2[256 + 64 * ch - 16 + fr]) * (1.0f / 1024.0f) + 1e-6f);
+                    pg = *(const PG8_LAS f32x4*)(X + ((ch - 1) * 2 + (fr - 14)) * 256 + cl + 4 * n) * rp; pv = *(const PG8_LAS f32x4*)(X + ((ch - 1) * 2 + (fr - 14)) * 256 + HALF + cl + 4 * n) * rp; }
+#pragma unroll
+                for (int m = 0; m < 4; ++m) {
+                    const f32x4 xg = acc[ai][0][m][n] * rs[ai][m], xv = acc[ai][1][m][n] * rs[ai][m];
+                    float go[4];
+#pragma unroll
+                    for (int e = 0; e < 4; ++e) {
+                        const float g1p = dpp_upd<0x111>(dpp_mov<0x121>(pg[e]), xg[e]), g2p = dpp_upd<0x112>(dpp_mov<0x122>(pg[e]), xg[e]);
+                        const float v1p = dpp_upd<0x111>(dpp_mov<0x121>(pv[e]), xv[e]), v2p = dpp_upd<0x112>(dpp_mov<0x122>(pv[e]), xv[e]);
+                        const float cg = bg[e] + g0[e] * g2p + g1[e] * g1p + g2[e] * xg[e];
+                        const float cv = bv[e] + v0[e] * v2p + v1[e] * v1p + v2[e] * xv[e];
+                        go[e] = silu_f(cg) * cv;
+                    }
+                    u32x2 w; w.x = cvt_pk_bf16(go[0], go[1]); w.y = cvt_pk_bf16(go[2], go[3]);
+                    *(u32x2*)(G + (size_t)(u.pm * BM + ai * HALF + wr * 64 + m * 16 + fr) * 2816 + chg) = w;
+                    pg = xg; pv = xv;
+                    asm volatile("" ::: "memory");
                 }
             }
+            asm volatile("" ::: "memory");
+        }
     }
 };
 
@@ -298,7 +354,7 @@
 constexpr size_t WS_QS = 26 * MiB, WS_PT = 26 * MiB + 128 * 1024, WS_ST1S = 26 * MiB + 256 * 1024, WS_ST2S = 26 * MiB + 320 * 1024, WS_PO = 27 * MiB;
 constexpr size_t WS_ST1 = 28 * MiB, WS_ST2 = 30 * MiB;
 constexpr size_t WS_H = 32 * MiB, WS_Q = 65 * MiB, WS_K = 82 * MiB, WS_VT = 99 * MiB, WS_U = 116 * MiB, WS_MIX = 149 * MiB;
-constexpr size_t WS_X1F = 182 * MiB, WS_X1B = 247 * MiB, WS_G = 280 * MiB, WS_X2F = 369 * MiB, WS_UP = 434 * MiB, WS_END = 612 * MiB;
+constexpr size_t WS_X1F = 182 * MiB, WS_X1B = 247 * MiB, WS_G = 280 * MiB, WS_X2F = 369 * MiB, WS_FB = 434 * MiB, WS_HB = 438 * MiB, WS_HM = 442 * MiB, WS_END = 443 * MiB;
 constexpr int CW_BAR = 4096;
 
 constexpr size_t O_YP = 0, O_YS = O_YP + (size_t)NB * SEQ * DM, O_KP = O_YS + (size_t)DBATCH * DM, O_VP = O_KP + (size_t)NB * TT * 512, O_POOLP = O_VP + (size_t)NB * TT * 512,
@@ -307,6 +363,7 @@
 
 constexpr int RING_OFF = 0, RING_BYTES = 131072;
 constexpr int LDSCTL_OFF = RING_BYTES, MISC_OFF = LDSCTL_OFF + 320;
+constexpr int XCH_OFF = RING_BYTES + 1024;
 constexpr int LDS_BYTES = 147456;
 
 #define GAS __attribute__((address_space(1)))
@@ -497,8 +554,33 @@
     return __builtin_bit_cast(bf16x8, p);
 }
 #define MFMA32(a, b, c) __builtin_amdgcn_mfma_f32_32x32x16_bf16((a), (b), (c), 0, 0, 0)
+__device__ __forceinline__ void att_a1(const LAS unsigned char* kb, const bf16x8 (&qf)[4], const f32x16& c0v, f32x16& z, int r32, int hi) {
+    z = c0v;
+#pragma unroll
+    for (int ks = 0; ks < 4; ++ks) { const bf16x8 a = *(const LAS bf16x8*)(kb + r32 * 128 + (((2 * ks + hi) ^ (r32 & 7)) << 4)); z = MFMA32(a, qf[ks], z); }
+}
+template <bool MASKED>
+__device__ __forceinline__ void att_a2(const bf16x8 (&uf)[2], const bf16x8& ones, f32x16& tot, const f32x16& z, f32x16& cum, int hi, int lim_hi, int lim_lo) {
+    f32x16 sp;
+#pragma unroll
+    for (int i = 0; i < 16; ++i) { const float e = __builtin_amdgcn_exp2f(z[i]); const float l = __builtin_amdgcn_logf(1.0f + e);
+        if (MASKED) { const int kr = (i & 3) + 8 * (i >> 2) + 4 * hi; sp[i] = (kr < lim_hi && kr >= lim_lo) ? l : 0.f; } else sp[i] = l; }
+    const bf16x8 sp0 = pack8v(sp, 0), sp1 = pack8v(sp, 1);
+    cum = MFMA32(uf[0], sp0, tot); cum = MFMA32(uf[1], sp1, cum);
+    tot = MFMA32(ones, sp0, tot); tot = MFMA32(ones, sp1, tot);
+}
+template <bool MASKED>
+__device__ __forceinline__ void att_b(const LAS unsigned char* vb, const f32x16& z, const f32x16& cum, f32x16& o0, f32x16& o1, int r32, int hi, int lim_hi, int lim_lo) {
+    f32x16 av;
+#pragma unroll
+    for (int i = 0; i < 16; ++i) { const float p = __builtin_amdgcn_exp2f(z[i] - cum[i]);
+        if (MASKED) { const int kr = (i & 3) + 8 * (i >> 2) + 4 * hi; av[i] = (kr < lim_hi && kr >= lim_lo) ? p : 0.f; } else av[i] = p; }
+    const bf16x8 a0 = pack8v(av, 0), a1 = pack8v(av, 1);
+    { const int d = r32;      const bf16x8 v0 = *(const LAS bf16x8*)(vb + d * 64 + (((0 + hi) ^ ((d >> 2) & 3)) << 4)), v1 = *(const LAS bf16x8*)(vb + d * 64 + (((2 + hi) ^ ((d >> 2) & 3)) << 4)); o0 = MFMA32(v0, a0, o0); o0 = MFMA32(v1, a1, o0); }
+    { const int d = 32 + r32; const bf16x8 v0 = *(const LAS bf16x8*)(vb + d * 64 + (((0 + hi) ^ ((d >> 2) & 3)) << 4)), v1 = *(const LAS bf16x8*)(vb + d * 64 + (((2 + hi) ^ ((d >> 2) & 3)) << 4)); o1 = MFMA32(v0, a0, o1); o1 = MFMA32(v1, a1, o1); }
+}
 __device__ __forceinline__ void attn_block(const Frame& F, const bf16* Q, const bf16* Kb, const bf16* VT, bf16* Mix, float c0, int b, int h, int J0, int nq) {
-    const int tid = F.tid, lane = F.lane, wave = F.wave;
+    const int lane = F.lane, wave = F.wave;
     const int r32 = lane & 31, hi = lane >> 5;
     const int J = J0 + wave; const bool act = wave < nq;
     const int bh = b * 8 + h;
@@ -514,42 +596,44 @@
         for (int j = 0; j < 8; ++j) uf[ks][j] = ((16 * ks + 8 * (j >> 2) + 4 * hi + (j & 3)) >= r32) ? (short)0x3F80 : (short)0;
 #pragma unroll
     for (int j = 0; j < 8; ++j) ones[j] = (short)0x3F80;
-    f32x16 c0v, tot, o0, o1;
-#pragma unroll
-    for (int i = 0; i < 16; ++i) { c0v[i] = c0; tot[i] = 0.f; o0[i] = 0.f; o1[i] = 0.f; }
-    const int jtop = J0 + nq - 1;
-    int ldst; const char* src;
-    if (tid < 256) { const int row = tid >> 3, ch = tid & 7; ldst = row * 128 + ((ch ^ (row & 7)) << 4); src = (const char*)(Kb + (size_t)bh * KSTREAM * 64) + tid * 16; }
-    else { const int t2 = tid - 256, d = t2 >> 2, ch = t2 & 3; ldst = 4096 + d * 64 + ((ch ^ ((d >> 2) & 3)) << 4); src = (const char*)(VT + (size_t)bh * NKT * 2048) + t2 * 16; }
-    u32x4 stage = *(const u32x4*)(src + (size_t)jtop * 4096);
-    int cur = 0;
-    for (int jt = jtop; jt >= 0; --jt) {
-        *(LAS u32x4*)(F.lds + RING_OFF + cur * 8192 + ldst) = stage;
-        __syncthreads();
-        if (jt > 0) stage = *(const u32x4*)(src + (size_t)(jt - 1) * 4096);
-        if (act && jt <= J) {
-            const LAS unsigned char* kb = F.lds + RING_OFF + cur * 8192;
-            const LAS unsigned char* vb = kb + 4096;
-            f32x16 z = c0v;
-#pragma unroll
-            for (int ks = 0; ks < 4; ++ks) { const bf16x8 a = *(const LAS bf16x8*)(kb + r32 * 128 + (((2 * ks + hi) ^ (r32 & 7)) << 4)); z = MFMA32(a, qf[ks], z); }
-            const int lim_hi = (jt == J) ? r32 : 32, lim_lo = (jt == 0) ? 16 : 0;
-            f32x16 sp;
-#pragma unroll
-            for (int i = 0; i < 16; ++i) { const int kr = (i & 3) + 8 * (i >> 2) + 4 * hi; const float e = __builtin_amdgcn_exp2f(z[i]); const float l = __builtin_amdgcn_logf(1.0f + e);
-                sp[i] = (kr < lim_hi && kr >= lim_lo) ? l : 0.f; }
-            const bf16x8 sp0 = pack8v(sp, 0), sp1 = pack8v(sp, 1);
-            f32x16 cum = MFMA32(uf[0], sp0, tot); cum = MFMA32(uf[1], sp1, cum);
-            tot = MFMA32(ones, sp0, tot); tot = MFMA32(ones, sp1, tot);
-            f32x16 av;
-#pragma unroll
-            for (int i = 0; i < 16; ++i) { const int kr = (i & 3) + 8 * (i >> 2) + 4 * hi; const float p = __builtin_amdgcn_exp2f(z[i] - cum[i]); av[i] = (kr < lim_hi && kr >= lim_lo) ? p : 0.f; }
-            const bf16x8 a0 = pack8v(av, 0), a1 = pack8v(av, 1);
-            { const int d = r32;      const bf16x8 v0 = *(const LAS bf16x8*)(vb + d * 64 + (((0 + hi) ^ ((d >> 2) & 3)) << 4)), v1 = *(const LAS bf16x8*)(vb + d * 64 + (((2 + hi) ^ ((d >> 2) & 3)) << 4)); o0 = MFMA32(v0, a0, o0); o0 = MFMA32(v1, a1, o0); }
-            { const int d = 32 + r32; const bf16x8 v0 = *(const LAS bf16x8*)(vb + d * 64 + (((0 + hi) ^ ((d >> 2) & 3)) << 4)), v1 = *(const LAS bf16x8*)(vb + d * 64 + (((2 + hi) ^ ((d >> 2) & 3)) << 4)); o1 = MFMA32(v0, a0, o1); o1 = MFMA32(v1, a1, o1); }
-        }
-        cur ^= 1;
-    }
+    f32x16 c0v, tot, o0, o1, zA, zB, cumA, cumB;
+#pragma unroll
+    for (int i = 0; i < 16; ++i) { c0v[i] = c0; tot[i] = 0.f; o0[i] = 0.f; o1[i] = 0.f; zA[i] = 0.f; zB[i] = 0.f; cumA[i] = 0.f; cumB[i] = 0.f; }
+    const int jtop = J0 + nq - 1, nt = jtop + 1;
+    const int tS = act ? jtop - J : nt;
+    const char* src; int dsto;
+    if (wave < 4) { const int row = 8 * wave + (lane >> 3), ch = lane & 7; src = (const char*)(Kb + (size_t)bh * KSTREAM * 64) + row * 128 + ((ch ^ (row & 7)) << 4); dsto = wave * 1024; }
+    else { const int d = 16 * (wave - 4) + (lane >> 2), ch = lane & 3; src = (const char*)(VT + (size_t)bh * NKT * 2048) + d * 64 + ((ch ^ ((d >> 2) & 3)) << 4); dsto = 4096 + (wave - 4) * 1024; }
+    LAS unsigned char* ring = F.lds + RING_OFF;
+#define ATT_DMA(t) __builtin_amdgcn_global_load_lds((const unsigned*)(src + (size_t)(jtop - (t)) * 4096), (LAS unsigned*)(ring + ((t) & 3) * 8192 + dsto), 16, 0, 0)
+#define ATT_LIMS(t, lh, ll) const int lh = ((t) == tS) ? r32 : 32, ll = ((t) == nt - 1) ? 16 : 0
+    ATT_DMA(0);
+    if (nt > 1) ATT_DMA(1);
+    if (nt > 2) ATT_DMA(2);
+    if (nt > 2) asm volatile("s_waitcnt vmcnt(2)" ::: "memory"); else if (nt > 1) asm volatile("s_waitcnt vmcnt(1)" ::: "memory"); else asm volatile("s_waitcnt vmcnt(0)" ::: "memory");
+    __builtin_amdgcn_s_barrier(); asm volatile("" ::: "memory");
+    if (tS == 0) { ATT_LIMS(0, lh, ll); att_a1(ring, qf, c0v, zA, r32, hi); att_a2<true>(uf, ones, tot, zA, cumA, hi, lh, ll); }
+#define ATT_ITER(t, zC, cumC, zN, cumN) do { \
+        if ((t) + 1 < nt) { if ((t) + 2 < nt) asm volatile("s_waitcnt vmcnt(1)" ::: "memory"); else asm volatile("s_waitcnt vmcnt(0)" ::: "memory"); } \
+        __builtin_amdgcn_s_barrier(); asm volatile("" ::: "memory"); \
+        if ((t) + 3 < nt) ATT_DMA((t) + 3); \
+        const LAS unsigned char* kbn = ring + (((t) + 1) & 3) * 8192; const LAS unsigned char* vbc = ring + ((t) & 3) * 8192 + 4096; \
+        if ((t) > tS && (t) + 2 < nt) { \
+            att_a1(kbn, qf, c0v, zN, r32, hi); att_b<false>(vbc, zC, cumC, o0, o1, r32, hi, 32, 0); att_a2<false>(uf, ones, tot, zN, cumN, hi, 32, 0); \
+        } else { \
+            const bool doA = ((t) + 1 < nt) && ((t) + 1 >= tS), doB = (t) >= tS && (t) < nt; \
+            if (doA) att_a1(kbn, qf, c0v, zN, r32, hi); \
+            if (doB) { ATT_LIMS((t), lh, ll); att_b<true>(vbc, zC, cumC, o0, o1, r32, hi, lh, ll); } \
+            if (doA) { ATT_LIMS((t) + 1, lh, ll); att_a2<true>(uf, ones, tot, zN, cumN, hi, lh, ll); } \
+        } \
+        asm volatile("s_waitcnt lgkmcnt(0)" ::: "memory"); } while (0)
+    for (int t = 0; t < nt; t += 2) {
+        ATT_ITER(t, zA, cumA, zB, cumB);
+        if (t + 1 < nt) ATT_ITER(t + 1, zB, cumB, zA, cumA);
+    }
+#undef ATT_ITER
+#undef ATT_LIMS
+#undef ATT_DMA
     if (act && (J >= 1 || (b == 0 && r32 >= 16))) {
         bf16* ob = Mix + (size_t)qrow * 1024 + h * 64;
 #pragma unroll
@@ -558,7 +642,7 @@
             u32x2 w1; w1.x = cvt_pk_bf16(o1[4 * g], o1[4 * g + 1]); w1.y = cvt_pk_bf16(o1[4 * g + 2], o1[4 * g + 3]); *(u32x2*)(ob + 32 + 8 * g + 4 * hi) = w1;
         }
     }
-    __syncthreads();
+    __builtin_amdgcn_s_barrier(); asm volatile("" ::: "memory");
 }
 
 template <int W>
@@ -674,7 +758,6 @@
 }
 
 struct Args { const void* in[20]; float* out; unsigned char* ws; };
-__device__ __forceinline__ float silu_f(float x) { return x * __builtin_amdgcn_rcpf(1.0f + __builtin_amdgcn_exp2f(-x * LOG2E)); }
 
 __global__ void __launch_bounds__(NWAVES * 64, 2) hymba_fwd(Args args) {
     extern __shared__ __attribute__((aligned(16))) unsigned char lds[];
@@ -685,7 +768,8 @@
     F.G = gridDim.x; { const int bx = blockIdx.x; F.vcu = (F.G % 8 == 0) ? (bx % 8) * (F.G / 8) + bx / 8 : bx; }
     typedef __attribute__((address_space(4))) const Args CArgs;
     CArgs* const KA = (CArgs*)__builtin_amdgcn_kernarg_segment_ptr();
-#define PHASE_PTRS() CArgs* A_ = KA; asm volatile("" : "+s"(A_)); unsigned char* const ws = A_->ws; float* const out = A_->out; (void)ws; (void)out
+#define PHASE_PTRS() CArgs* A_ = KA; asm volatile("" : "+s"(A_)); unsigned char* const ws = A_->ws; float* const out = A_->out; (void)ws; (void)out; \
+    { int t_ = threadIdx.x; asm volatile("" : "+v"(t_)); F.tid = t_; F.lane = t_ & 63; }
 #define INP(T, i) ((const T*)A_->in[i])
 #define x_prompt INP(float, 0)
 #define x_sample INP(float, 1)
@@ -729,7 +813,9 @@
 #define X1B ((bf16*)(ws + WS_X1B))
 #define Gb ((bf16*)(ws + WS_G))
 #define X2F ((float*)(ws + WS_X2F))
-#define UPb ((bf16*)(ws + WS_UP))
+#define FBb ((float*)(ws + WS_FB))
+#define HBb ((float*)(ws + WS_HB))
+#define HMb ((float*)(ws + WS_HM))
 
     for (int u = F.tid; u < (LDS_BYTES - LDSCTL_OFF) / 4; u += NWAVES * 64) ((LAS unsigned*)(F.lds + LDSCTL_OFF))[u] = 0u;
     __syncthreads();
@@ -782,6 +868,9 @@
     xcd_barrier(bar);
 
     { PHASE_PTRS();
+    if ((F.vcu & 1) == 0)
+        for (int it = F.vcu; it < 512; it += F.G)
+            decode_item(QS, cache_k, cache_v, page_table, PO, PT, sb_bias[F.wave] * LOG2E, it >> 4, it & 15, F.wave, F.lane);
     {
         const int st = F.vcu >> 3, p = F.vcu & 7, b = st >> 3, h = st & 7;
         const float c0 = sb_bias[h] * LOG2E;
@@ -791,8 +880,9 @@
     }
     pool_unit(F, Ub, WPOOL, Mix, F.vcu >> 2, F.vcu & 3);
     __syncthreads();
-    for (int it = F.vcu; it < 512; it += F.G)
-        decode_item(QS, cache_k, cache_v, page_table, PO, PT, sb_bias[F.wave] * LOG2E, it >> 4, it & 15, F.wave, F.lane);
+    if ((F.vcu & 1) != 0)
+        for (int it = F.vcu; it < 512; it += F.G)
+            decode_item(QS, cache_k, cache_v, page_table, PO, PT, sb_bias[F.wave] * LOG2E, it >> 4, it & 15, F.wave, F.lane);
     }
     xcd_barrier(bar);
 
@@ -834,70 +924,61 @@
     { PHASE_PTRS();
     {
         LAS float* rr = (LAS float*)(F.lds + RING_OFF + 65536 + 8192);
-        for (int it = blockIdx.x; it < 352; it += F.G) {
-            const int rb[1] = {16 * it};
-            small_gemm48<1>(F, X1B + (size_t)ROW_META * DM, DM, WUP, DM, rb);
-            if (F.tid < 48) { float s = 0.f; for (int i = 0; i < 64; ++i) s += ST1S[F.tid * 64 + i]; rr[F.tid] = 1.0f / sqrtf(s * (1.f / 1024.f) + 1e-6f); }
+        LAS float* T2 = (LAS float*)(F.lds + RING_OFF + 65536);
+        for (int it = blockIdx.x; it < 176; it += F.G) {
+            const int c0 = 16 * it, rb[2] = {(c0 >> 7) * 256 + (c0 & 127), (c0 >> 7) * 256 + (c0 & 127) + 128};
+            small_gemm48<2>(F, X1B + (size_t)ROW_META * DM, DM, WUP, DM, rb);
+            if (F.tid < 48) { float sm = 0.f; for (int i = 0; i < 64; ++i) sm += ST1S[F.tid * 64 + i]; rr[F.tid] = 1.0f / sqrtf(sm * (1.f / 1024.f) + 1e-6f); }
+            __syncthreads();
+            for (int idx = F.tid; idx < 48 * 32; idx += 512) T2[idx] *= rr[idx >> 5];
             __syncthreads();
             for (int idx = F.tid; idx < 768; idx += 512) {
-                const int r = idx >> 4, c = idx & 15, pc = 16 * it + c; const float v = T[idx] * rr[r];
-                UPb[(size_t)(ROW_META + r) * DUP + pc] = f2bf(v);
-                if (r >= 16) { const int ch = ((pc >> 7) & 1) * DFF + (pc >> 8) * 128 + (pc & 127); out[O_CONVS + ((size_t)(r - 16) * 2 + 1) * DUP + ch] = v; }
+                const int r = idx >> 4, c = idx & 15, ch = c0 + c;
+                const float xg = T2[r * 32 + c], xv = T2[r * 32 + 16 + c];
+                float g1, g2, v1, v2;
+                if (r < 16) { g1 = r >= 1 ? T2[(r - 1) * 32 + c] : 0.f; g2 = r >= 2 ? T2[(r - 2) * 32 + c] : 0.f; v1 = r >= 1 ? T2[(r - 1) * 32 + 16 + c] : 0.f; v2 = r >= 2 ? T2[(r - 2) * 32 + 16 + c] : 0.f;
+                    if (r >= 14) { HMb[(size_t)(r - 14) * DUP + rb[0] + c] = xg; HMb[(size_t)(r - 14) * DUP + rb[1] + c] = xv; } }
+                else { const int sm = r - 16; g2 = state_conv[((size_t)sm * 2 + 0) * DUP + ch]; g1 = state_conv[((size_t)sm * 2 + 1) * DUP + ch]; v2 = state_conv[((size_t)sm * 2 + 0) * DUP + DFF + ch]; v1 = state_conv[((size_t)sm * 2 + 1) * DUP + DFF + ch];
+                    out[O_CONVS + ((size_t)sm * 2 + 1) * DUP + ch] = xg; out[O_CONVS + ((size_t)sm * 2 + 1) * DUP + DFF + ch] = xv; }
+                const float cg = conv_b[ch] + conv_w[ch] * g2 + conv_w[DUP + ch] * g1 + conv_w[2 * DUP + ch] * xg;
+                const float cv = conv_b[DFF + ch] + conv_w[DFF + ch] * v2 + conv_w[DUP + DFF + ch] * v1 + conv_w[2 * DUP + DFF + ch] * xv;
+                Gb[(size_t)(ROW_META + r) * DFF + ch] = f2bf(pg8::silu_f(cg) * cv);
             }
         }
     }
     __syncthreads();
     {
         pg8::Gemm g{X1B, WUP, MREAL, DUP, DM}; pg8::StaticOrder S; S.init(MREAL, DUP, F.G, (int)blockIdx.x);
-        pg8::EpiUpRaw E{UPb, ST1, out + O_CONVP};
-        pg8::gemm_phase<pg8::EpiUpRaw, pg8::StaticOrder, true, true>(F.lds + RING_OFF, g, S, E);
+        pg8::EpiUpConv E{Gb, ST1, out + O_CONVP, conv_w, conv_b, FBb, HBb, (LAS float*)(F.lds + XCH_OFF)};
+        pg8::gemm_phase<pg8::EpiUpConv, pg8::StaticOrder, true, true>(F.lds + RING_OFF, g, S, E);
     }
     }
     xcd_barrier(bar);
 
     { PHASE_PTRS();
     {
-        const long NIT = (long)NROWS * 352;
-        for (long w = (long)F.vcu * 512 + F.tid; w < NIT; w += (long)F.G * 512) {
-            const int row = (int)(w / 352), c8 = (int)(w % 352), c = 8 * c8, pcg = (c >> 7) * 256 + (c & 127);
-            float xg[3][8], xv[3][8];
-            { const u32x4 a = *(const u32x4*)(UPb + (size_t)row * DUP + pcg), bq = *(const u32x4*)(UPb + (size_t)row * DUP + pcg + 128);
-#pragma unroll
-              for (int e = 0; e < 4; ++e) { xg[2][2 * e] = __uint_as_float(a[e] << 16); xg[2][2 * e + 1] = __uint_as_float(a[e] & 0xffff0000u); xv[2][2 * e] = __uint_as_float(bq[e] << 16); xv[2][2 * e + 1] = __uint_as_float(bq[e] & 0xffff0000u); } }
-            if (row >= ROW_SAMP) {
-                const int s = row - ROW_SAMP;
-#pragma unroll
-                for (int k = 0; k < 2; ++k) { const float* sg = state_conv + ((size_t)s * 2 + k) * DUP + c;
-#pragma unroll
-                    for (int e = 0; e < 8; ++e) { xg[k][e] = sg[e]; xv[k][e] = sg[DFF + e]; } }
-            } else {
-                int p1, p2;
-                if (row >= ROW_META) { const int m = row - ROW_META; p1 = m >= 1 ? row - 1 : -1; p2 = m >= 2 ? row - 2 : -1; }
-                else { const int t = row & 4095; p1 = t >= 1 ? row - 1 : ROW_META + 15; p2 = t >= 2 ? row - 2 : (t == 1 ? ROW_META + 15 : ROW_META + 14); }
-#pragma unroll
-                for (int k = 0; k < 2; ++k) { const int pr = k == 0 ? p2 : p1;
-                    if (pr >= 0) { const u32x4 a = *(const u32x4*)(UPb + (size_t)pr * DUP + pcg), bq = *(const u32x4*)(UPb + (size_t)pr * DUP + pcg + 128);
-#pragma unroll
-                        for (int e = 0; e < 4; ++e) { xg[k][2 * e] = __uint_as_float(a[e] << 16); xg[k][2 * e + 1] = __uint_as_float(a[e] & 0xffff0000u); xv[k][2 * e] = __uint_as_float(bq[e] << 16); xv[k][2 * e + 1] = __uint_as_float(bq[e] & 0xffff0000u); } }
-                    else {
-#pragma unroll
-                        for (int e = 0; e < 8; ++e) { xg[k][e] = 0.f; xv[k][e] = 0.f; } } }
+        pg8::StaticOrder S; S.init(MREAL, DM, F.G, (int)blockIdx.x); pg8::Unit u0;
+        if (S.next(0, u0) && F.tid < 352) {
+            const int pm = u0.pm, c = 8 * F.tid, pcg = (c >> 7) * 256 + (c & 127);
+            const float* hp = (pm & 15) == 0 ? HMb : HBb + (size_t)(pm - 1) * 2 * DUP;
+            const float* fp = FBb + (size_t)pm * 2 * DUP;
+#pragma unroll
+            for (int j = 0; j < 2; ++j) {
+                const float* x2g = j == 0 ? hp : hp + DUP; const float* x1g = j == 0 ? hp + DUP : fp; const float* x0g = fp + j * DUP;
+                float gg[8];
+#pragma unroll
+                for (int e = 0; e < 8; ++e) {
+                    const float cg = conv_b[c + e] + conv_w[c + e] * x2g[pcg + e] + conv_w[DUP + c + e] * x1g[pcg + e] + conv_w[2 * DUP + c + e] * x0g[pcg + e];
+                    const float cv = conv_b[DFF + c + e] + conv_w[DFF + c + e] * x2g[pcg + 128 + e] + conv_w[DUP + DFF + c + e] * x1g[pcg + 128 + e] + conv_w[2 * DUP + DFF + c + e] * x0g[pcg + 128 + e];
+                    gg[e] = pg8::silu_f(cg) * cv;
+                }
+                u32x4 o; o.x = cvt_pk_bf16(gg[0], gg[1]); o.y = cvt_pk_bf16(gg[2], gg[3]); o.z = cvt_pk_bf16(gg[4], gg[5]); o.w = cvt_pk_bf16(gg[6], gg[7]);
+                *(u32x4*)(Gb + (size_t)(pm * 256 + j) * DFF + c) = o;
             }
-            float gg[8];
-#pragma unroll
-            for (int e = 0; e < 8; ++e) {
-                const float cg = conv_b[c + e] + conv_w[c + e] * xg[0][e] + conv_w[DUP + c + e] * xg[1][e] + conv_w[2 * DUP + c + e] * xg[2][e];
-                const float cv = conv_b[DFF + c + e] + conv_w[DFF + c + e] * xv[0][e] + conv_w[DUP + DFF + c + e] * xv[1][e] + conv_w[2 * DUP + DFF + c + e] * xv[2][e];
-                gg[e] = silu_f(cg) * cv;
-            }
-            u32x4 o; o.x = cvt_pk_bf16(gg[0], gg[1]); o.y = cvt_pk_bf16(gg[2], gg[3]); o.z = cvt_pk_bf16(gg[4], gg[5]); o.w = cvt_pk_bf16(gg[6], gg[7]);
-            *(u32x4*)(Gb + (size_t)row * DFF + c) = o;
-        }
-    }
-    }
-    xcd_barrier(bar);
-
-    { PHASE_PTRS();
+        }
+        asm volatile("s_waitcnt vmcnt(0)" ::: "memory");
+        __syncthreads();
+    }
     for (int it = blockIdx.x; it < 64; it += F.G) {
         const int rb[1] = {16 * it};
         small_gemm48<1>(F, Gb + (size_t)ROW_META * DFF, DFF, WDN, DFF, rb);
```

After: 1.009 ms. 1.18x faster.
